# Kernel optimization log

Hardware: AMD Instinct MI355X
Metric: run time of the kernel (lower is better)

## Reference

```python
"""Hybrid parallel-head-group decoder layer (Hymba-style integration).

One layer = one adaLN-modulated pre-RMSNorm mixer sub-layer. A single combined
input projection feeds two head groups that read the same normalised input:
  A) chunked causal spatial-gating MLP (gMLP SGU, chunks of 128, per-head 128x128
     lower-triangular position-mixing matrices),
  B) DSA-style sparse attention: a lightning indexer (relu scores, per-query head
     weights) selects k = min(256, SEQ/4) causal keys per query, which are gathered
     and attended with GQA + QK-norm + shared T5 relative-position bias.
Each branch is widened Mamba-style with a SiLU gate path. Branch outputs are
RMS-normalised, gated, concatenated over head groups and sent through one output
projection; the residual update is gated by the adaLN gate.

Inputs:  x (BATCH, SEQ, D_MODEL) float32, c (BATCH, D_MODEL) float32, parameters.
Output:  (BATCH, SEQ, D_MODEL) float32.
"""
import math
import jax, jax.numpy as jnp
from jax import lax
import numpy as np

D_MODEL = 4096
BATCH = 4
SEQ = 2048
DEPTH = 1

MIX_WIDTH = D_MODEL
W_A = MIX_WIDTH // 2
W_B = MIX_WIDTH - W_A
CHUNK = 128
A_HEADS = 16
A_HEAD_DIM = W_A // A_HEADS
HEAD_DIM = 128
B_HEADS = W_B // HEAD_DIM
B_KV_HEADS = 4
B_GROUP = B_HEADS // B_KV_HEADS
IDX_HEADS = 32
IDX_DIM = 128
TOPK_MAX = 256
Q_BLOCK = 128
NUM_BUCKETS = 32
MAX_DISTANCE = 128
EPS = 1e-6
NEG = -1e30

IN_SPLITS = (W_A, W_A, W_A,
             W_B, B_KV_HEADS * HEAD_DIM, B_KV_HEADS * HEAD_DIM, W_B,
             IDX_HEADS * IDX_DIM, IDX_DIM, IDX_HEADS)
N_IN = sum(IN_SPLITS)


def rms_norm(x, g):
    xf = x.astype(jnp.float32)
    y = xf * lax.rsqrt(jnp.mean(xf * xf, axis=-1, keepdims=True) + EPS)
    return (y * g.astype(jnp.float32)).astype(x.dtype)


def layer_norm(x, g, b):
    xf = x.astype(jnp.float32)
    mu = jnp.mean(xf, axis=-1, keepdims=True)
    var = jnp.mean(jnp.square(xf - mu), axis=-1, keepdims=True)
    y = (xf - mu) * lax.rsqrt(var + EPS)
    return (y * g.astype(jnp.float32) + b.astype(jnp.float32)).astype(x.dtype)


def t5_bucket(dist):
    """Unidirectional T5 bucket of causal distance dist = t - s >= 0."""
    max_exact = NUM_BUCKETS // 2
    n = jnp.maximum(dist, 0)
    nf = jnp.maximum(n, 1).astype(jnp.float32)
    large = max_exact + (jnp.log(nf / max_exact) / math.log(MAX_DISTANCE / max_exact)
                         * (NUM_BUCKETS - max_exact)).astype(jnp.int32)
    large = jnp.minimum(large, NUM_BUCKETS - 1)
    return jnp.where(n < max_exact, n, large)


def chunked_sgu(u, v, ln_v_g, ln_v_b, w_s, b_s):
    """u, v: (B, S, W_A) -> (B, S, W_A); causal spatial gating within 128-chunks."""
    B, S, _ = u.shape
    u = jax.nn.gelu(u)
    v = layer_norm(jax.nn.gelu(v), ln_v_g, ln_v_b)
    n_chunks = S // CHUNK
    v = v.reshape(B, n_chunks, CHUNK, A_HEADS, A_HEAD_DIM)
    u = u.reshape(B, n_chunks, CHUNK, A_HEADS, A_HEAD_DIM)
    ws = w_s * jnp.tril(jnp.ones((CHUNK, CHUNK), w_s.dtype))[None]
    sp = jnp.einsum('hts,bnshc->bnthc', ws, v) + b_s.T[None, None, :, :, None]
    return (u * sp).reshape(B, S, W_A)


def sparse_attention(q, k, v, q_idx, k_idx, w_idx, rel_bias, k_sel):
    """q (B,S,HB,DH), k/v (B,S,KV,DH), q_idx (B,S,HI,DI), k_idx (B,S,DI), w_idx (B,S,HI)."""
    B, S = q.shape[:2]
    n_blocks = S // Q_BLOCK
    s_pos = jnp.arange(S)
    qg = q.reshape(B, S, B_KV_HEADS, B_GROUP, HEAD_DIM)
    gather = jax.vmap(lambda seq, ids: seq[ids])
    k_idx32 = k_idx.astype(jnp.float32)

    def block(i):
        t0 = i * Q_BLOCK
        qb = lax.dynamic_slice_in_dim(qg, t0, Q_BLOCK, axis=1)
        qib = lax.dynamic_slice_in_dim(q_idx, t0, Q_BLOCK, axis=1)
        wib = lax.dynamic_slice_in_dim(w_idx, t0, Q_BLOCK, axis=1)
        t_pos = t0 + jnp.arange(Q_BLOCK)
        dots = jnp.einsum('bqhd,bsd->bqhs', qib.astype(jnp.float32), k_idx32)
        score = jnp.einsum('bqh,bqhs->bqs', wib.astype(jnp.float32), jax.nn.relu(dots))
        causal = s_pos[None, :] <= t_pos[:, None]
        score = jnp.where(causal[None], score, -jnp.inf)
        _, sel = lax.top_k(score, k_sel)
        valid = sel <= t_pos[None, :, None]
        ks = gather(k, sel)
        vs = gather(v, sel)
        logits = jnp.einsum('bqgrd,bqkgd->bqgrk', qb, ks).astype(jnp.float32) * (HEAD_DIM ** -0.5)
        bias = rel_bias[t5_bucket(t_pos[None, :, None] - sel)].astype(jnp.float32)
        bias = bias.reshape(B, Q_BLOCK, k_sel, B_KV_HEADS, B_GROUP).transpose(0, 1, 3, 4, 2)
        logits = jnp.where(valid[:, :, None, None, :], logits + bias, NEG)
        p = jax.nn.softmax(logits, axis=-1).astype(vs.dtype)
        o = jnp.einsum('bqgrk,bqkgd->bqgrd', p, vs)
        return o.reshape(B, Q_BLOCK, W_B)

    out = lax.map(block, jnp.arange(n_blocks))
    return out.transpose(1, 0, 2, 3).reshape(B, S, W_B)


def hybrid_layer(x, c, w_ada, b_ada, norm_g, w_in, ln_v_g, ln_v_b, w_s, b_s,
                 q_norm_g, k_norm_g, out_norm_a_g, out_norm_b_g, w_out, rel_bias, k_sel):
    B, S, D = x.shape
    mod = jax.nn.silu(c) @ w_ada + b_ada
    shift, scale, gate = jnp.split(mod, 3, axis=-1)
    h = rms_norm(x, norm_g) * (1 + scale[:, None, :]) + shift[:, None, :]
    z = h @ w_in
    offs = np.cumsum(IN_SPLITS)[:-1].tolist()
    uA, vA, gA, qB, kB, vB, gB, qI, kI, wI = jnp.split(z, offs, axis=-1)
    yA = chunked_sgu(uA, vA, ln_v_g, ln_v_b, w_s, b_s)
    q = rms_norm(qB.reshape(B, S, B_HEADS, HEAD_DIM), q_norm_g)
    k = rms_norm(kB.reshape(B, S, B_KV_HEADS, HEAD_DIM), k_norm_g)
    v = vB.reshape(B, S, B_KV_HEADS, HEAD_DIM)
    q_idx = qI.reshape(B, S, IDX_HEADS, IDX_DIM)
    w_idx = wI * (IDX_HEADS ** -0.5 * IDX_DIM ** -0.5)
    yB = sparse_attention(q, k, v, q_idx, kI, w_idx, rel_bias, k_sel)
    yA = rms_norm(yA, out_norm_a_g) * jax.nn.silu(gA)
    yB = rms_norm(yB, out_norm_b_g) * jax.nn.silu(gB)
    y = jnp.concatenate([yA, yB], axis=-1) @ w_out
    return x + gate[:, None, :] * y


def setup_inputs(seed: int = 0) -> dict:
    key = jax.random.key(seed)
    ks = jax.random.split(key, 16)
    f = jnp.float32
    nrm = lambda k, shape: jax.random.normal(k, shape, f)
    return {
        "x": nrm(ks[0], (BATCH, SEQ, D_MODEL)),
        "c": nrm(ks[1], (BATCH, D_MODEL)),
        "w_ada": nrm(ks[2], (DEPTH, D_MODEL, 3 * D_MODEL)) * (0.5 * D_MODEL ** -0.5),
        "b_ada": nrm(ks[3], (DEPTH, 3 * D_MODEL)) * 0.01,
        "norm_g": 1.0 + 0.02 * nrm(ks[4], (DEPTH, D_MODEL)),
        "w_in": nrm(ks[5], (DEPTH, D_MODEL, N_IN)) * D_MODEL ** -0.5,
        "ln_v_g": 1.0 + 0.02 * nrm(ks[6], (DEPTH, W_A)),
        "ln_v_b": 0.02 * nrm(ks[7], (DEPTH, W_A)),
        "w_s": nrm(ks[8], (DEPTH, A_HEADS, CHUNK, CHUNK)) * (0.5 * CHUNK ** -0.5),
        "b_s": 1.0 + 0.1 * nrm(ks[9], (DEPTH, A_HEADS, CHUNK)),
        "q_norm_g": 1.0 + 0.02 * nrm(ks[10], (DEPTH, HEAD_DIM)),
        "k_norm_g": 1.0 + 0.02 * nrm(ks[11], (DEPTH, HEAD_DIM)),
        "rel_bias": 0.5 * nrm(ks[12], (NUM_BUCKETS, B_HEADS)),
        "out_norm_a_g": 1.0 + 0.02 * nrm(ks[13], (DEPTH, W_A)),
        "out_norm_b_g": 1.0 + 0.02 * nrm(ks[14], (DEPTH, W_B)),
        "w_out": nrm(ks[15], (DEPTH, MIX_WIDTH, D_MODEL)) * MIX_WIDTH ** -0.5,
    }


def reference(x, c, w_ada, b_ada, norm_g, w_in, ln_v_g, ln_v_b, w_s, b_s,
              q_norm_g, k_norm_g, rel_bias, out_norm_a_g, out_norm_b_g, w_out):
    k_sel = min(TOPK_MAX, x.shape[1] // 4)
    for l in range(DEPTH):
        x = hybrid_layer(x, c, w_ada[l], b_ada[l], norm_g[l], w_in[l], ln_v_g[l], ln_v_b[l],
                         w_s[l], b_s[l], q_norm_g[l], k_norm_g[l], out_norm_a_g[l],
                         out_norm_b_g[l], w_out[l], rel_bias, k_sel)
    return x
```

## Files before the change

kernel.hip:

```cpp
#include <hip/hip_runtime.h>
#include <hip/hip_cooperative_groups.h>
#include <cstdio>
#include <cstdint>
namespace cg = cooperative_groups;

#define LAS __attribute__((address_space(3)))
typedef _Float16 h8 __attribute__((ext_vector_type(8)));
typedef _Float16 h4 __attribute__((ext_vector_type(4)));
typedef _Float16 h2 __attribute__((ext_vector_type(2)));
typedef float f32x2 __attribute__((ext_vector_type(2)));
typedef float f32x4 __attribute__((ext_vector_type(4)));
typedef float f32x16 __attribute__((ext_vector_type(16)));
typedef unsigned u32x2 __attribute__((ext_vector_type(2)));
typedef unsigned u32x4 __attribute__((ext_vector_type(4)));

constexpr int NB = 4, SEQ = 2048, DM = 4096, NT = NB * SEQ;
constexpr int NZ = 15520, NZP = 15616;
constexpr int C_U = 0, C_V = 2048, C_GA = 4096, C_QB = 6144, C_KB = 8192, C_VB = 8704, C_GB = 9216, C_QI = 11264, C_KI = 15360, C_WI = 15488;
constexpr float EPS = 1e-6f;
constexpr int TOPK = 256;
constexpr int KSPLIT = 16;

constexpr size_t MiB = 1u << 20;
constexpr size_t WS_WTIN = 1 * MiB;
constexpr size_t WS_WTOUT = 123 * MiB;
constexpr size_t WS_H = 155 * MiB;
constexpr size_t WS_U = 219 * MiB;
constexpr size_t WS_V = 251 * MiB;
constexpr size_t WS_GA = 283 * MiB;
constexpr size_t WS_QB = 315 * MiB;
constexpr size_t WS_KB = 347 * MiB;
constexpr size_t WS_VV = 355 * MiB;
constexpr size_t WS_GB = 363 * MiB;
constexpr size_t WS_QI = 395 * MiB;
constexpr size_t WS_KI = 459 * MiB;
constexpr size_t WS_WI = 463 * MiB;
constexpr size_t WS_MODP = 464 * MiB;
constexpr size_t WS_MOD = 467 * MiB;
constexpr size_t WS_VSTAT = 468 * MiB;
constexpr size_t WS_MASK = 470 * MiB;
constexpr size_t WS_Y = 472 * MiB;
constexpr size_t WS_SSQA = 536 * MiB;
constexpr size_t WS_SSQB = 537 * MiB;
constexpr size_t WS_KN = 538 * MiB;
constexpr size_t WS_WS16 = 546 * MiB;
constexpr size_t WS_END = 547 * MiB;

constexpr int LDS_BYTES = 147456;
constexpr int LDS_X = 131072;

__device__ __forceinline__ float wave_sum(float v) {
#pragma unroll
    for (int o = 1; o < 64; o <<= 1) v += __shfl_xor(v, o);
    return v;
}
__device__ __forceinline__ float wave_max(float v) {
#pragma unroll
    for (int o = 1; o < 64; o <<= 1) v = fmaxf(v, __shfl_xor(v, o));
    return v;
}
constexpr float Y8_SA = 8.f, Y8_SB = 32.f, W8_S = 256.f;
__device__ __forceinline__ float clamp448(float v) { return __builtin_amdgcn_fmed3f(v, -448.f, 448.f); }
__device__ __forceinline__ unsigned pk_fp8x4(float a, float b, float c, float d) {
    int r = __builtin_amdgcn_cvt_pk_fp8_f32(clamp448(a), clamp448(b), 0, false); r = __builtin_amdgcn_cvt_pk_fp8_f32(clamp448(c), clamp448(d), r, true); return (unsigned)r; }
__device__ __forceinline__ unsigned pk_h2(float lo, float hi) { h2 v = {(_Float16)lo, (_Float16)hi}; return __builtin_bit_cast(unsigned, v); }
__device__ __forceinline__ float fast_exp(float x) { return __builtin_amdgcn_exp2f(x * 1.44269504089f); }
__device__ __forceinline__ float gelu_tanh(float x) {
    const float u = 1.5957691216f * (x + 0.044715f * x * x * x);
    return x * __builtin_amdgcn_rcpf(1.0f + fast_exp(-u));
}
__device__ __forceinline__ float relu1(float x) { float r; asm("v_max_f32 %0, 0, %1" : "=v"(r) : "v"(x)); return r; }
__device__ __forceinline__ float silu_f(float x) { return x * __builtin_amdgcn_rcpf(1.0f + fast_exp(-x)); }
__device__ __forceinline__ unsigned cvtpk_bf16(float lo, float hi) { unsigned r; asm volatile("v_cvt_pk_bf16_f32 %0, %1, %2" : "=v"(r) : "v"(lo), "v"(hi)); return r; }

namespace pg8 {
constexpr int BM = 256, BK = 64, HALF = 128, HTB = HALF * BK * 2, STAGE_BYTES = 8 * HTB, NXCD = 8, WGM = 8;
__host__ __device__ __forceinline__ int lds_byte(int r, int c) { const int st = (r >> 4) * 2 + (c >> 5), rr = r & 15, cc = c & 31, ob = rr * 64 + cc * 2; return st * 1024 + (ob ^ (((ob >> 9) & 1) << 5)); }
__host__ __device__ __forceinline__ void stage_rc(int b, int& R, int& C) { const int st = b / 1024, sb = b % 1024, swz = sb ^ (((sb >> 9) & 1) << 5); R = (st >> 1) * 16 + swz / 64; C = (st & 1) * 32 + (swz % 64) / 2; }
__host__ __device__ __forceinline__ int perm32(int rho) { const int n = rho >> 4, i = rho & 15; return 8 * (i >> 2) + 4 * n + (i & 3); }
typedef int i32x8 __attribute__((ext_vector_type(8)));
__device__ __forceinline__ i32x8 pg8_cat(h8 lo, h8 hi) { const u32x4 a = __builtin_bit_cast(u32x4, lo), b = __builtin_bit_cast(u32x4, hi); return (i32x8){(int)a.x, (int)a.y, (int)a.z, (int)a.w, (int)b.x, (int)b.y, (int)b.z, (int)b.w}; }
struct Unit { int pm, pn; };
struct Gemm { const void* A; const void* Bt; int M, N, K; };
struct StaticOrder {
    int nM, nN, nwg, G, c;
    __host__ __device__ void init(int M, int N, int G_, int c_) { nM = M / BM; nN = N / BM; nwg = nM * nN; G = G_; c = c_; }
    __host__ __device__ bool next(int i, Unit& u) const {
        const long L = (long)i * G + c; if (L >= nwg) return false;
        int wgid = (int)L; { const int q = nwg / NXCD, r = nwg % NXCD, xcd = wgid % NXCD, off = wgid / NXCD; wgid = (xcd < r ? xcd * (q + 1) : r * (q + 1) + (xcd - r) * q) + off; }
        const int nig = WGM * nN, gid = wgid / nig, fm = gid * WGM, gsz = (nM - fm) < WGM ? (nM - fm) : WGM;
        u.pm = fm + ((wgid % nig) % gsz); u.pn = (wgid % nig) / gsz; return true;
    }
};

template <class Epi, bool ALIGN_EPI = true, bool SP2 = true, bool FP8 = false>
__device__ __forceinline__ void gemm_phase(LAS unsigned char* lds, const Gemm g, const StaticOrder& S, const Epi& E) {
    const int tid = threadIdx.x, wid = __builtin_amdgcn_readfirstlane(tid >> 6), lane = tid & 63, wr = wid >> 2, wc = wid & 3, fr = lane & 15, fq = lane >> 4;
    const int K = g.K, RB = FP8 ? K : 2 * K  , nt = RB / 128;
    unsigned voffA[2], voffB[2];
#pragma unroll
    for (int i = 0; i < 2; ++i) { int R, C; stage_rc(tid * 16 + i * 8192, R, C); const int Rb = Epi::PERM ? ((R & ~31) + perm32(R & 31)) : R;
        voffA[i] = (unsigned)(R * RB + 2 * C); voffB[i] = (unsigned)(Rb * RB + 2 * C); }
    const size_t kstep = (size_t)(BK * 2);
    const size_t hstep = (size_t)HALF * RB;
    const size_t tstep = 2 * hstep;
    const unsigned ldsw = (unsigned)wid * 1024u;
    const int aoff = lds_byte(wr * 64 + fr, fq * 8), boff = lds_byte(wc * 32 + fr, fq * 8);
#define PG8_SA(b, h) (((b) * 2 + (h)) * HTB)
#define PG8_SB(b, h) ((4 + (b) * 2 + (h)) * HTB)
#define PG8_STAGE(bufoff, gbase, voff) do { _Pragma("unroll") for (int _i = 0; _i < 2; ++_i) { unsigned _v = (voff)[_i]; if constexpr (FP8) asm volatile("" : "+v"(_v)); \
        __builtin_amdgcn_global_load_lds((const unsigned*)((const char*)(gbase) + _v), (LAS unsigned*)(lds + (bufoff) + ldsw + _i * 8192), 16, 0, 0); } } while (0)
#define PG8_LDA(dst, b, h) do { _Pragma("unroll") for (int m = 0; m < 4; ++m) _Pragma("unroll") for (int k = 0; k < 2; ++k) dst[m][k] = *(const LAS h8*)(lds + PG8_SA(b, h) + aoff + m * 2048 + k * 1024); } while (0)
#define PG8_LDB(dst, b, h) do { _Pragma("unroll") for (int n = 0; n < 2; ++n) _Pragma("unroll") for (int k = 0; k < 2; ++k) dst[n][k] = *(const LAS h8*)(lds + PG8_SB(b, h) + boff + n * 2048 + k * 1024); } while (0)
#define PG8_MMA(ai, bj, At, Bt) do { __builtin_amdgcn_s_setprio(1); \
        if constexpr (FP8) { _Pragma("unroll") for (int m = 0; m < 4; ++m) _Pragma("unroll") for (int n = 0; n < 2; ++n) \
            acc[ai][bj][m][n] = __builtin_amdgcn_mfma_scale_f32_16x16x128_f8f6f4(pg8_cat(Bt[n][0], Bt[n][1]), pg8_cat(At[m][0], At[m][1]), acc[ai][bj][m][n], 0, 0, 0, 0x7F7F7F7F, 0, 0x7F7F7F7F); } \
        else { _Pragma("unroll") for (int m = 0; m < 4; ++m) _Pragma("unroll") for (int n = 0; n < 2; ++n) _Pragma("unroll") for (int k = 0; k < 2; ++k) \
            acc[ai][bj][m][n] = __builtin_amdgcn_mfma_f32_16x16x32_f16(Bt[n][k], At[m][k], acc[ai][bj][m][n], 0, 0, 0); } \
        __builtin_amdgcn_s_setprio(0); } while (0)
#define PG8_WAIT_V(n) asm volatile("s_waitcnt vmcnt(" #n ")" ::: "memory")
#define PG8_WAIT_L(n) asm volatile("s_waitcnt lgkmcnt(" #n ")" ::: "memory")
#define PG8_BAR __builtin_amdgcn_s_barrier()
#define PG8_SCHED __builtin_amdgcn_sched_barrier(0)
    Unit cur, nxt; int ui = 0;
    if (!S.next(0, cur)) return;
    f32x4 acc[2][2][4][2];
#pragma unroll
    for (int a = 0; a < 2; ++a)
#pragma unroll
        for (int b = 0; b < 2; ++b)
#pragma unroll
            for (int m = 0; m < 4; ++m)
#pragma unroll
                for (int n = 0; n < 2; ++n) acc[a][b][m][n] = (f32x4){0.f, 0.f, 0.f, 0.f};
    h8 At[4][2], B0[2][2], B1[2][2];
    const char* cA = (const char*)g.A + (size_t)cur.pm * tstep; const char* cB = (const char*)g.Bt + (size_t)cur.pn * tstep;
    if constexpr (Epi::HAS_MID) E.begin(cur, ui, lds);
    if constexpr (SP2) {
        PG8_STAGE(PG8_SB(0, 0), cB, voffB); PG8_STAGE(PG8_SB(0, 1), cB + hstep, voffB); PG8_STAGE(PG8_SA(0, 0), cA, voffA); PG8_STAGE(PG8_SA(0, 1), cA + hstep, voffA);
        if (wr == 1) PG8_BAR;
        PG8_WAIT_V(2); PG8_BAR;
        PG8_STAGE(PG8_SB(1, 0), cB + kstep, voffB); PG8_STAGE(PG8_SA(1, 0), cA + kstep, voffA); PG8_STAGE(PG8_SB(1, 1), cB + hstep + kstep, voffB);
        PG8_WAIT_V(6); PG8_BAR;
    } else {
        PG8_STAGE(PG8_SB(0, 0), cB, voffB); PG8_STAGE(PG8_SA(0, 0), cA, voffA); PG8_STAGE(PG8_SB(0, 1), cB + hstep, voffB); PG8_STAGE(PG8_SA(0, 1), cA + hstep, voffA);
        if (wr == 1) PG8_BAR;
        PG8_WAIT_V(4); PG8_BAR;
        PG8_STAGE(PG8_SB(1, 0), cB + kstep, voffB); PG8_STAGE(PG8_SA(1, 0), cA + kstep, voffA); PG8_STAGE(PG8_SB(1, 1), cB + hstep + kstep, voffB);
        PG8_WAIT_V(6); PG8_BAR;
    }
    for (;;) {
        const bool has_next = S.next(ui + 1, nxt);
        const char* nA = has_next ? (const char*)g.A + (size_t)nxt.pm * tstep : cA; const char* nB = has_next ? (const char*)g.Bt + (size_t)nxt.pn * tstep : cB;
        for (int t = 0; t < nt; t += 2) {
            const bool last = (t == nt - 2);
            const char* a1 = cA + (size_t)(t + 1) * kstep;
            const char* a2 = last ? nA : cA + (size_t)(t + 2) * kstep; const char* b2 = last ? nB : cB + (size_t)(t + 2) * kstep;
            const char* a3 = a2 + kstep; const char* b3 = b2 + kstep;
            if constexpr (Epi::HAS_MID) { if (t == nt / 2) E.mid(acc, ui, wr, fr, lds); }
            if constexpr (SP2) {
            PG8_LDB(B0, 0, 0); PG8_LDB(B1, 0, 1); PG8_SCHED; PG8_LDA(At, 0, 0); PG8_STAGE(PG8_SA(1, 1), a1 + hstep, voffA);
            PG8_WAIT_V(8); PG8_WAIT_L(0); PG8_BAR; PG8_MMA(0, 0, At, B0); PG8_MMA(0, 1, At, B1); PG8_BAR; PG8_SCHED;
            PG8_LDA(At, 0, 1); PG8_STAGE(PG8_SB(0, 0), b2, voffB); PG8_STAGE(PG8_SB(0, 1), b2 + hstep, voffB); PG8_STAGE(PG8_SA(0, 0), a2, voffA);
            PG8_WAIT_V(8); PG8_WAIT_L(0); PG8_BAR; PG8_MMA(1, 0, At, B0); PG8_MMA(1, 1, At, B1); PG8_BAR; PG8_SCHED;
            PG8_LDB(B0, 1, 0); PG8_LDB(B1, 1, 1); PG8_SCHED; PG8_LDA(At, 1, 0); PG8_STAGE(PG8_SA(0, 1), a2 + hstep, voffA);
            PG8_WAIT_V(8); PG8_WAIT_L(0); PG8_BAR; PG8_MMA(0, 0, At, B0); PG8_MMA(0, 1, At, B1); PG8_BAR; PG8_SCHED;
            PG8_LDA(At, 1, 1); PG8_STAGE(PG8_SB(1, 0), b3, voffB); PG8_STAGE(PG8_SB(1, 1), b3 + hstep, voffB); PG8_STAGE(PG8_SA(1, 0), a3, voffA);
            PG8_WAIT_V(8); PG8_WAIT_L(0); PG8_BAR; PG8_MMA(1, 0, At, B0); PG8_MMA(1, 1, At, B1); PG8_BAR; PG8_SCHED;
            } else {
            PG8_LDB(B0, 0, 0); PG8_SCHED; PG8_LDA(At, 0, 0); PG8_STAGE(PG8_SA(1, 1), a1 + hstep, voffA);
            PG8_WAIT_L(8); PG8_BAR; PG8_WAIT_L(0); PG8_MMA(0, 0, At, B0); PG8_BAR; PG8_SCHED;
            PG8_LDB(B1, 0, 1); PG8_STAGE(PG8_SB(0, 0), b2, voffB);
            PG8_BAR; PG8_WAIT_L(0); PG8_MMA(0, 1, At, B1); PG8_BAR;
            PG8_LDA(At, 0, 1); PG8_STAGE(PG8_SA(0, 0), a2, voffA);
            PG8_BAR; PG8_WAIT_L(0); PG8_MMA(1, 0, At, B0); PG8_BAR; PG8_SCHED;
            PG8_STAGE(PG8_SB(0, 1), b2 + hstep, voffB);
            PG8_WAIT_V(6); PG8_BAR; PG8_MMA(1, 1, At, B1); PG8_BAR;
            PG8_LDB(B0, 1, 0); PG8_SCHED; PG8_LDA(At, 1, 0); PG8_STAGE(PG8_SA(0, 1), a2 + hstep, voffA);
            PG8_WAIT_L(8); PG8_BAR; PG8_WAIT_L(0); PG8_MMA(0, 0, At, B0); PG8_BAR; PG8_SCHED;
            PG8_LDB(B1, 1, 1); PG8_STAGE(PG8_SB(1, 0), b3, voffB);
            PG8_BAR; PG8_WAIT_L(0); PG8_MMA(0, 1, At, B1); PG8_BAR;
            PG8_LDA(At, 1, 1); PG8_STAGE(PG8_SA(1, 0), a3, voffA);
            PG8_BAR; PG8_WAIT_L(0); PG8_MMA(1, 0, At, B0); PG8_BAR; PG8_SCHED;
            PG8_STAGE(PG8_SB(1, 1), b3 + hstep, voffB);
            PG8_WAIT_V(6); PG8_BAR; PG8_MMA(1, 1, At, B1); PG8_BAR;
                    }
        }
        if constexpr (ALIGN_EPI) { if (wr == 0) PG8_BAR; }
        E(acc, cur, ui, wr, wc, fr, fq, lds);
        if constexpr (Epi::HAS_AFTER) E.after_unit(ui);
        if (!has_next) break;
#pragma unroll
        for (int a = 0; a < 2; ++a)
#pragma unroll
            for (int b = 0; b < 2; ++b)
#pragma unroll
                for (int m = 0; m < 4; ++m)
#pragma unroll
                    for (int n = 0; n < 2; ++n) acc[a][b][m][n] = (f32x4){0.f, 0.f, 0.f, 0.f};
        cur = nxt; cA = nA; cB = nB; ++ui;
        if constexpr (Epi::HAS_MID) E.begin(cur, ui, lds);
        if constexpr (ALIGN_EPI) { if (wr == 1) PG8_BAR; }
    }
    PG8_WAIT_V(0);
    if constexpr (!ALIGN_EPI) { if (wr == 0) PG8_BAR; }
    PG8_BAR;
#undef PG8_SA
#undef PG8_SB
#undef PG8_STAGE
#undef PG8_LDA
#undef PG8_LDB
#undef PG8_MMA
#undef PG8_WAIT_V
#undef PG8_WAIT_L
#undef PG8_BAR
#undef PG8_SCHED
}
}

struct EpiZ {
    static constexpr bool PERM = true, HAS_MID = false, HAS_AFTER = true;
    unsigned char* ws; float* WI; f32x2* VSTAT; unsigned* done5;
    __device__ __forceinline__ void begin(const pg8::Unit&, int, LAS unsigned char*) const {}
    __device__ __forceinline__ void mid(f32x4 (&)[2][2][4][2], int, int, int, LAS unsigned char*) const {}
    __device__ __forceinline__ void after_unit(int ui) const {
        if (ui == 5) {
            asm volatile("s_waitcnt vmcnt(0)" ::: "memory");
            __syncthreads();
            if (threadIdx.x == 0) {
                __builtin_amdgcn_fence(__ATOMIC_RELEASE, "agent");
                asm volatile("s_waitcnt vmcnt(0)" ::: "memory");
                __hip_atomic_fetch_add(done5, 1u, __ATOMIC_RELAXED, __HIP_MEMORY_SCOPE_AGENT);
            }
        }
    }
    __device__ __forceinline__ void operator()(const f32x4 (&acc)[2][2][4][2], const pg8::Unit& u, int, int wr, int wc, int fr, int fq, LAS unsigned char*) const {
        const int pn = u.pn;
        const int kind = pn < 16 ? 1 : ((pn < 24 || (pn >= 36 && pn < 44)) ? 2 : 0);
        const bool stats = (pn >= 8 && pn < 16);
        const bool blocked = pn < 24;
        size_t base; int ld, cofs;
        if (pn < 8) { base = WS_U; ld = 0; cofs = pn * 256; }
        else if (pn < 16) { base = WS_V; ld = 0; cofs = (pn - 8) * 256; }
        else if (pn < 24) { base = WS_GA; ld = 0; cofs = (pn - 16) * 256; }
        else if (pn < 32) { base = WS_QB; ld = 2048; cofs = (pn - 24) * 256; }
        else if (pn < 34) { base = WS_KB; ld = 512; cofs = (pn - 32) * 256; }
        else if (pn < 36) { base = WS_VV; ld = 512; cofs = (pn - 34) * 256; }
        else if (pn < 44) { base = WS_GB; ld = 2048; cofs = (pn - 36) * 256; }
        else if (pn < 60) { base = WS_QI; ld = 4096; cofs = (pn - 44) * 256; }
        else { base = WS_KI; ld = 128; cofs = 0; }
        _Float16* dst = (_Float16*)(ws + base);
        const int row0 = u.pm * 256 + wr * 64 + fr, cl = wc * 32 + 8 * fq;
#pragma unroll
        for (int ai = 0; ai < 2; ++ai)
#pragma unroll
            for (int m = 0; m < 4; ++m) {
                const int row = row0 + ai * 128 + m * 16;
                float s1 = 0.f, s2 = 0.f;
#pragma unroll
                for (int bj = 0; bj < 2; ++bj) {
                    float v[8];
#pragma unroll
                    for (int j = 0; j < 4; ++j) { v[j] = acc[ai][bj][m][0][j]; v[4 + j] = acc[ai][bj][m][1][j]; }
                    if (kind == 1) {
#pragma unroll
                        for (int j = 0; j < 8; ++j) v[j] = gelu_tanh(v[j]);
                    } else if (kind == 2) {
#pragma unroll
                        for (int j = 0; j < 8; ++j) v[j] = silu_f(v[j]);
                    }
                    if (stats) {
#pragma unroll
                        for (int j = 0; j < 8; ++j) { s1 += v[j]; s2 += v[j] * v[j]; }
                    }
                    u32x4 w;
                    if (pn == 34 || pn == 35) { w.x = cvtpk_bf16(v[0], v[1]); w.y = cvtpk_bf16(v[2], v[3]); w.z = cvtpk_bf16(v[4], v[5]); w.w = cvtpk_bf16(v[6], v[7]); }
                    else { w.x = pk_h2(v[0], v[1]); w.y = pk_h2(v[2], v[3]); w.z = pk_h2(v[4], v[5]); w.w = pk_h2(v[6], v[7]); }
                    if (blocked) {
                        const int head = (cofs >> 7) + bj;
                        *(u32x4*)(dst + ((size_t)((row >> 7) * 16 + head) * 128 + (row & 127)) * 128 + cl) = w;
                    } else if (pn < 60) {
                        *(u32x4*)(dst + (size_t)row * ld + cofs + bj * 128 + cl) = w;
                    } else if (bj == 0) {
                        *(u32x4*)(dst + (size_t)row * 128 + cl) = w;
                    } else if (wc == 0) {
                        float* wp = WI + (size_t)row * 32 + 8 * fq;
                        *(f32x4*)wp = (f32x4){v[0], v[1], v[2], v[3]} * 0.015625f;
                        *(f32x4*)(wp + 4) = (f32x4){v[4], v[5], v[6], v[7]} * 0.015625f;
                    }
                }
                if (stats) {
                    s1 += __shfl_xor(s1, 16); s1 += __shfl_xor(s1, 32);
                    s2 += __shfl_xor(s2, 16); s2 += __shfl_xor(s2, 32);
                    if (fq == 0) VSTAT[(size_t)row * 32 + (pn - 8) * 4 + wc] = (f32x2){s1, s2};
                }
            }
    }
};

struct EpiOut {
    static constexpr bool PERM = false, HAS_MID = true, HAS_AFTER = false;
    const float* x; float* out; const float* mod; const float* ssqa; const float* ssqb;
    __device__ __forceinline__ void begin(const pg8::Unit& u, int ui, LAS unsigned char* lds) const {
        const int tid = threadIdx.x;
        if (tid < 256) {
            const int row = u.pm * 256 + tid;
            const f32x4* pa = (const f32x4*)(ssqa + (size_t)row * 16);
            f32x4 a0 = pa[0], a1 = pa[1], a2 = pa[2], a3 = pa[3];
            const f32x4* pb = (const f32x4*)(ssqb + (size_t)row * 16);
            f32x4 b0 = pb[0], b1 = pb[1], b2 = pb[2], b3 = pb[3];
            b0 = (b0 + b1) + (b2 + b3);
            a0 = (a0 + a1) + (a2 + a3);
            const float sa = (a0[0] + a0[1]) + (a0[2] + a0[3]), sb = (b0[0] + b0[1]) + (b0[2] + b0[3]);
            const float ra = 1.0f / sqrtf(sa * (1.0f / 2048.0f) + EPS), rb = 1.0f / sqrtf(sb * (1.0f / 2048.0f) + EPS);
            LAS f32x2* F = (LAS f32x2*)(lds + LDS_X) + (ui & 1) * 256;
            F[tid] = (f32x2){(ra * Y8_SB) / (rb * Y8_SA), rb * (1.0f / (Y8_SB * W8_S))};
        }
    }
    __device__ __forceinline__ void mid(f32x4 (&acc)[2][2][4][2], int ui, int wr, int fr, LAS unsigned char* lds) const {
        asm volatile("" : "+v"(fr));
        const LAS f32x2* F = (const LAS f32x2*)(lds + LDS_X) + (ui & 1) * 256;
#pragma unroll
        for (int ai = 0; ai < 2; ++ai)
#pragma unroll
            for (int m = 0; m < 4; ++m) {
                const float r = F[ai * 128 + wr * 64 + m * 16 + fr].x;
#pragma unroll
                for (int bj = 0; bj < 2; ++bj)
#pragma unroll
                    for (int n = 0; n < 2; ++n) acc[ai][bj][m][n] = acc[ai][bj][m][n] * r;
            }
    }
    __device__ __forceinline__ void operator()(const f32x4 (&acc)[2][2][4][2], const pg8::Unit& u, int ui, int wr, int wc, int fr, int fq, LAS unsigned char* lds) const {
        asm volatile("" : "+v"(fr), "+v"(fq));
        const LAS f32x2* F = (const LAS f32x2*)(lds + LDS_X) + (ui & 1) * 256;
        const int b = u.pm >> 3;
        const int col0 = u.pn * 256 + wc * 32 + 4 * fq;
        f32x4 gv[2][2];
#pragma unroll
        for (int bj = 0; bj < 2; ++bj)
#pragma unroll
            for (int n = 0; n < 2; ++n) gv[bj][n] = *(const f32x4*)(mod + (size_t)b * 3 * DM + 2 * DM + col0 + bj * 128 + n * 16);
        f32x4 xa[2][2], xb[2][2];
#define EPO_LOAD(dst, g_) do { const int rl_ = ((g_) >> 2) * 128 + wr * 64 + ((g_) & 3) * 16 + fr; const size_t off_ = (size_t)(u.pm * 256 + rl_) * DM + col0; \
        _Pragma("unroll") for (int bj = 0; bj < 2; ++bj) _Pragma("unroll") for (int n = 0; n < 2; ++n) dst[bj][n] = *(const f32x4*)(x + off_ + bj * 128 + n * 16); } while (0)
#define EPO_STORE(src, g_) do { const int rl_ = ((g_) >> 2) * 128 + wr * 64 + ((g_) & 3) * 16 + fr; const size_t off_ = (size_t)(u.pm * 256 + rl_) * DM + col0; const float rb_ = F[rl_].y; \
        _Pragma("unroll") for (int bj = 0; bj < 2; ++bj) _Pragma("unroll") for (int n = 0; n < 2; ++n) \
            __builtin_nontemporal_store(src[bj][n] + gv[bj][n] * (acc[(g_) >> 2][bj][(g_) & 3][n] * rb_), (f32x4*)(out + off_ + bj * 128 + n * 16)); } while (0)
        EPO_LOAD(xa, 0);
        EPO_LOAD(xb, 1); EPO_STORE(xa, 0); asm volatile("" ::: "memory");
        EPO_LOAD(xa, 2); EPO_STORE(xb, 1); asm volatile("" ::: "memory");
        EPO_LOAD(xb, 3); EPO_STORE(xa, 2); asm volatile("" ::: "memory");
        EPO_LOAD(xa, 4); EPO_STORE(xb, 3); asm volatile("" ::: "memory");
        EPO_LOAD(xb, 5); EPO_STORE(xa, 4); asm volatile("" ::: "memory");
        EPO_LOAD(xa, 6); EPO_STORE(xb, 5); asm volatile("" ::: "memory");
        EPO_LOAD(xb, 7); EPO_STORE(xa, 6); asm volatile("" ::: "memory");
        EPO_STORE(xb, 7);
#undef EPO_LOAD
#undef EPO_STORE
    }
};


namespace att {
typedef short bf16x8 __attribute__((ext_vector_type(8)));
typedef short s16x4 __attribute__((ext_vector_type(4)));
#define ATT_KSWZ(row, colB) ((row) * 256 + ((colB) ^ (((row) & 7) << 4)))
#define ATT_SBAR() __builtin_amdgcn_sched_barrier(0)
__device__ __forceinline__ int crow(int r, int hi) { return (r & 3) + 8 * (r >> 2) + 4 * hi; }
__device__ __forceinline__ int v_st(int k, int c) { const int kk = (k & ~0xC) | ((k & 4) << 1) | ((k & 8) >> 1); return ((kk >> 3) * 4 + (c >> 5)) * 512 + ((kk & 7) * 32 + (c & 31)) * 2; }
__device__ __forceinline__ int v_rd_base(int lane) { return ((lane & 3) << 3) | (((lane >> 2) & 3) << 6) | (((lane >> 4) & 1) << 5) | (((lane >> 5) & 1) << 8); }
constexpr int v_rd_off(int d0, int ks, int half) { return d0 * 512 + ks * 4096 + half * 2048; }
template <int OFF> __device__ __forceinline__ s16x4 tr_read(int vb) {
    s16x4 r; asm volatile("ds_read_b64_tr_b16 %0, %1 offset:%2" : "=&v"(r) : "v"(vb), "i"(OFF) : "memory"); return r;
}
template <int D0> __device__ __forceinline__ void pv_one(f32x16& od, int vb, bf16x8 pa0, bf16x8 pa1, bf16x8 pa2, bf16x8 pa3) {
    const s16x4 l0 = tr_read<v_rd_off(D0, 0, 0)>(vb), h0 = tr_read<v_rd_off(D0, 0, 1)>(vb), l1 = tr_read<v_rd_off(D0, 1, 0)>(vb), h1 = tr_read<v_rd_off(D0, 1, 1)>(vb);
    const s16x4 l2 = tr_read<v_rd_off(D0, 2, 0)>(vb), h2 = tr_read<v_rd_off(D0, 2, 1)>(vb), l3 = tr_read<v_rd_off(D0, 3, 0)>(vb), h3 = tr_read<v_rd_off(D0, 3, 1)>(vb);
    asm volatile("s_waitcnt lgkmcnt(0)" ::: "memory"); ATT_SBAR();
#define ATT_PK(L, H) (bf16x8){L[0], L[1], L[2], L[3], H[0], H[1], H[2], H[3]}
    od = __builtin_amdgcn_mfma_f32_32x32x16_bf16(pa0, ATT_PK(l0, h0), od, 0, 0, 0);
    od = __builtin_amdgcn_mfma_f32_32x32x16_bf16(pa1, ATT_PK(l1, h1), od, 0, 0, 0);
    od = __builtin_amdgcn_mfma_f32_32x32x16_bf16(pa2, ATT_PK(l2, h2), od, 0, 0, 0);
    od = __builtin_amdgcn_mfma_f32_32x32x16_bf16(pa3, ATT_PK(l3, h3), od, 0, 0, 0);
#undef ATT_PK
}
__device__ __forceinline__ void qkt(f32x16& p0, f32x16& p1, const LAS unsigned char* Ks, const h8* qr, int r32, int hi) {
#pragma unroll
    for (int r = 0; r < 16; ++r) { p0[r] = 0.f; p1[r] = 0.f; }
#pragma unroll
    for (int d0 = 0; d0 < 8; ++d0) { const int cb = (d0 * 16 + hi * 8) * 2;
        const h8 b0 = *(const LAS h8*)(Ks + ATT_KSWZ(r32, cb));
        const h8 b1 = *(const LAS h8*)(Ks + ATT_KSWZ(32 + r32, cb));
        p0 = __builtin_amdgcn_mfma_f32_32x32x16_f16(b0, qr[d0], p0, 0, 0, 0);
        p1 = __builtin_amdgcn_mfma_f32_32x32x16_f16(b1, qr[d0], p1, 0, 0, 0); }
}
constexpr int L_V = 0, L_K = 32768, L_MSK = 65536, L_LI = L_MSK + 64 * 66 * 4, L_DT = L_LI + 1024, L_BK = L_DT + 4096, L_GQK = L_BK + 512, L_RB = L_GQK + 512, L_END = L_RB + 2048;
}


#define XB_TMO      128
#define XB_XCNT(j)  (256  + 64 * (j))
#define XB_XSUB(j)  (1280 + 64 * (j))
#define XB_XGEN(j)  (2304 + 64 * (j))
#define XB_TOP      3328
#define XB_TOPGEN   3392
#define XCD_BAR_WORDS 3456
#define XB_SPIN_CAP (1u << 18)
__device__ __forceinline__ unsigned xb_ld(unsigned* p)              { return __hip_atomic_load(p, __ATOMIC_RELAXED, __HIP_MEMORY_SCOPE_AGENT); }
__device__ __forceinline__ unsigned xb_add(unsigned* p, unsigned v) { return __hip_atomic_fetch_add(p, v, __ATOMIC_RELAXED, __HIP_MEMORY_SCOPE_AGENT); }
__device__ __forceinline__ unsigned xb_xcc_id() { return (unsigned)__builtin_amdgcn_s_getreg((3 << 11) | 20) & 0xFu; }
#define XB_SPIN(cond, bar) do { unsigned _sp = 0; while (cond) { __builtin_amdgcn_s_sleep(1); \
    if ((++_sp & 255u) == 0u) { if (xb_ld(&(bar)[XB_TMO])) break; if (_sp > XB_SPIN_CAP) { atomicAdd(&(bar)[XB_TMO], 1u); break; } } } } while (0)
struct XcdBarrier { unsigned* bar; unsigned x; volatile LAS unsigned* st; };
__device__ __forceinline__ XcdBarrier xcd_barrier_post(unsigned* bar, volatile LAS unsigned* st) {
    XcdBarrier b; b.bar = bar; b.x = xb_xcc_id(); b.st = st;
    if (threadIdx.x == 0) (void)xb_add(&bar[XB_XCNT(b.x)], 1u);
    return b;
}
__device__ __forceinline__ void xcd_barrier_complete(unsigned* bar, unsigned x, unsigned& nloc, unsigned& nx) {
    const unsigned G = gridDim.x * gridDim.y * gridDim.z;
    unsigned sum, cnt, mine, sp = 0u;
    for (;;) {
        sum = 0u; cnt = 0u; mine = 0u;
#pragma unroll
        for (unsigned j = 0; j < 16; ++j) { const unsigned c = xb_ld(&bar[XB_XCNT(j)]); sum += c; cnt += (c > 0u) ? 1u : 0u; mine = (j == x) ? c : mine; }
        if (sum == G) break;
        __builtin_amdgcn_s_sleep(1);
        if ((++sp & 255u) == 0u) { if (xb_ld(&bar[XB_TMO])) break; if (sp > XB_SPIN_CAP) { atomicAdd(&bar[XB_TMO], 1u); break; } }
    }
    nloc = mine > 0u ? mine : 1u; nx = cnt > 0u ? cnt : 1u;
}
__device__ __forceinline__ void xcd_barrier(const XcdBarrier& b) {
    asm volatile("s_waitcnt vmcnt(0)" ::: "memory");
    __syncthreads();
    if (threadIdx.x == 0) {
        unsigned* bar = b.bar;
        __builtin_amdgcn_s_waitcnt(0);
        unsigned nloc = b.st[0], nx = b.st[1];
        if (nloc == 0u) { xcd_barrier_complete(bar, b.x, nloc, nx); b.st[0] = nloc; b.st[1] = nx; }
        const unsigned old = xb_add(&bar[XB_XSUB(b.x)], 1u);
        const unsigned gen = old / nloc;
        if (old + 1u == (gen + 1u) * nloc) {
            __builtin_amdgcn_fence(__ATOMIC_RELEASE, "agent");
            asm volatile("s_waitcnt vmcnt(0)" ::: "memory");
            const unsigned og = xb_add(&bar[XB_TOP], 1u);
            const unsigned tg = og / nx;
            if (og + 1u == (tg + 1u) * nx) xb_add(&bar[XB_TOPGEN], 1u);
            else XB_SPIN(xb_ld(&bar[XB_TOPGEN]) == tg, bar);
            __builtin_amdgcn_fence(__ATOMIC_ACQUIRE, "agent");
            xb_add(&bar[XB_XGEN(b.x)], 1u);
            asm volatile("s_waitcnt vmcnt(0)" ::: "memory");
        } else {
            XB_SPIN(xb_ld(&bar[XB_XGEN(b.x)]) == gen, bar);
            __builtin_amdgcn_fence(__ATOMIC_ACQUIRE, "agent");
            asm volatile("s_waitcnt vmcnt(0)" ::: "memory");
        }
    }
    __syncthreads();
}

__device__ __forceinline__ void topk_select(unsigned (&uk)[32], int t, unsigned* mrow, int lane, LAS unsigned* cb) {
    if (t + 1 <= TOPK) {
#pragma unroll 4
        for (int i = 0; i < 32; ++i) {
            const unsigned long long m = __ballot(64 * i + lane <= t);
            if (lane == 0) *(u32x2*)(mrow + 2 * i) = (u32x2){(unsigned)m, (unsigned)(m >> 32)};
        }
        return;
    }
#define TK_COUNT(cand_, cnt_) do { int c0_ = 0, c1_ = 0; \
        _Pragma("unroll") for (int i = 0; i < 32; i += 2) { c0_ += (uk[i] >= (cand_)) ? 1 : 0; c1_ += (uk[i + 1] >= (cand_)) ? 1 : 0; } \
        int c_ = c0_ + c1_; \
        c_ += __builtin_amdgcn_update_dpp(0, c_, 0xB1, 0xF, 0xF, false); c_ += __builtin_amdgcn_update_dpp(0, c_, 0x4E, 0xF, 0xF, false); \
        c_ += __builtin_amdgcn_update_dpp(0, c_, 0x141, 0xF, 0xF, false); c_ += __builtin_amdgcn_update_dpp(0, c_, 0x140, 0xF, 0xF, false); \
        cnt_ = __builtin_amdgcn_readlane(c_, 0) + __builtin_amdgcn_readlane(c_, 16) + __builtin_amdgcn_readlane(c_, 32) + __builtin_amdgcn_readlane(c_, 48); } while (0)
    unsigned M = 0u;
#pragma unroll
    for (int i = 0; i < 32; ++i) M = uk[i] > M ? uk[i] : M;
#pragma unroll
    for (int o = 1; o < 64; o <<= 1) { const unsigned v = (unsigned)__shfl_xor((int)M, o); M = v > M ? v : M; }
    M = (unsigned)__builtin_amdgcn_readfirstlane((int)M);
    unsigned T = 0u; bool exact = false; int bit = 31;
    int cnt_lo = 1 << 30, cnt_hi = 0;
#pragma unroll 1
    for (int nb = 8; nb >= 5; --nb) {
        const unsigned P = M & ~((1u << (32 - nb)) - 1u);
        int cnt; TK_COUNT(P, cnt);
        if (cnt >= TOPK) { T = P; bit = 31 - nb; cnt_lo = cnt; exact = (cnt == TOPK); break; }
    }
#pragma unroll 1
    for (; bit >= 0 && !exact && cnt_lo - cnt_hi > 64; --bit) {
        const unsigned cand = T | (1u << bit);
        int cnt; TK_COUNT(cand, cnt);
        if (cnt >= TOPK) { T = cand; cnt_lo = cnt; } else cnt_hi = cnt;
        if (cnt == TOPK) exact = true;
    }
#undef TK_COUNT
    if (!exact && bit >= 0) {
        const unsigned top = T >> (bit + 1);
        int base = 0;
#pragma unroll
        for (int i = 0; i < 32; ++i) {
            const bool al = (uk[i] >> (bit + 1)) == top;
            const unsigned long long m = __ballot(al);
            if (m) {
                if (al) cb[base + (int)__builtin_amdgcn_mbcnt_hi((unsigned)(m >> 32), __builtin_amdgcn_mbcnt_lo((unsigned)m, 0u))] = uk[i];
                base += __popcll(m);
            }
        }
        asm volatile("s_waitcnt lgkmcnt(0)" ::: "memory");
        const unsigned key = (lane < base) ? cb[lane] : 0u;
        const int r = TOPK - cnt_hi;
#pragma unroll 1
        for (int b = bit; b >= 0; --b) {
            const unsigned cand = T | (1u << b);
            if (__popcll(__ballot(key >= cand)) >= r) T = cand;
        }
        exact = (cnt_hi + __popcll(__ballot(key >= T)) == TOPK);
    }
    asm volatile("" : "+v"(T));
    if (exact) {
#pragma unroll
        for (int i = 0; i < 32; ++i) {
            const unsigned long long m = __ballot(uk[i] >= T);
            if (lane == 0) *(u32x2*)(mrow + 2 * i) = (u32x2){(unsigned)m, (unsigned)(m >> 32)};
        }
    } else {
        int cgt = 0;
#pragma unroll
        for (int i = 0; i < 32; ++i) cgt += __popcll(__ballot(uk[i] > T));
        int need = TOPK - cgt;
#pragma unroll 1
        for (int i = 0; i < 32; ++i) {
            unsigned ui = 0u;
#pragma unroll
            for (int q = 0; q < 32; ++q) ui = (q == i) ? uk[q] : ui;
            const unsigned long long gt = __ballot(ui > T);
            unsigned long long eq = __ballot(ui == T);
            int ce = __popcll(eq);
            while (ce > need) { eq &= ~(1ull << (63 - __clzll(eq))); --ce; }
            need -= ce;
            const unsigned long long m = gt | eq;
            if (lane == 0) *(u32x2*)(mrow + 2 * i) = (u32x2){(unsigned)m, (unsigned)(m >> 32)};
        }
    }
}

struct GmlpPar { const float* ln_v_g; const float* ln_v_b; const float* b_s; const float* out_norm_a_g; };
__device__ __forceinline__ void gmlp_unit(int un, const _Float16* UBl, const _Float16* VBl, const _Float16* GABl, const _Float16* WS16, const f32x2* VSTAT, unsigned char* Y, float* SSQA,
                                          const GmlpPar a, LAS unsigned char* lds, int tid, int lane, int wave) {
    LAS _Float16* vnT = (LAS _Float16*)lds;
    LAS float* sp = (LAS float*)(lds + 34816);
    LAS float* mu = (LAS float*)(lds + 34816 + 67584);
    const int r32 = lane & 31, hi = lane >> 5, tb = wave >> 1, chalf = wave & 1;
    const int hh = un & 15, nchk = (un >> 4) & 15, b = un >> 8;
    const int tok0 = b * SEQ + nchk * 128, c0 = hh * 128;
    const size_t tile = (size_t)((b * 16 + nchk) * 16 + hh) * 16384;
    const int tq = tid >> 5, cq = tid & 31;
    const int stt = tid >> 2, spart = tid & 3;
    f32x2 stv[8];
    { const f32x2* vp = VSTAT + (size_t)(tok0 + stt) * 32 + spart * 8;
#pragma unroll
      for (int q = 0; q < 8; ++q) stv[q] = vp[q]; }
    const int vcc = (tid & 15) * 8;
    h8 gvv[4];
#pragma unroll
    for (int p = 0; p < 4; ++p) gvv[p] = __builtin_nontemporal_load((const h8*)(VBl + tile + ((p * 512 + tid) >> 4) * 128 + vcc));
    const f32x4 lg0 = *(const f32x4*)(a.ln_v_g + c0 + vcc), lg1 = *(const f32x4*)(a.ln_v_g + c0 + vcc + 4);
    const f32x4 lb0 = *(const f32x4*)(a.ln_v_b + c0 + vcc), lb1 = *(const f32x4*)(a.ln_v_b + c0 + vcc + 4);
    h8 wfr[8];
    { const _Float16* wp = WS16 + ((size_t)hh * 128 + 32 * tb + r32) * 128 + 8 * hi;
#pragma unroll
      for (int kk = 0; kk < 8; ++kk) wfr[kk] = (kk <= 2 * tb + 1) ? *(const h8*)(wp + 16 * kk) : (h8){0, 0, 0, 0, 0, 0, 0, 0}; }
    h4 gu[8], gg[8]; float bsv[8];
#pragma unroll
    for (int i = 0; i < 8; ++i) { const int tt = tq * 8 + i; gu[i] = __builtin_nontemporal_load((const h4*)(UBl + tile + tt * 128 + 4 * cq)); gg[i] = __builtin_nontemporal_load((const h4*)(GABl + tile + tt * 128 + 4 * cq)); bsv[i] = a.b_s[hh * 128 + tt]; }
    const f32x4 og = *(const f32x4*)(a.out_norm_a_g + c0 + 4 * cq);
    __syncthreads();
    {
        float s1 = 0.f, s2 = 0.f;
#pragma unroll
        for (int q = 0; q < 8; ++q) { s1 += stv[q].x; s2 += stv[q].y; }
        s1 += __shfl_xor(s1, 1); s1 += __shfl_xor(s1, 2); s2 += __shfl_xor(s2, 1); s2 += __shfl_xor(s2, 2);
        const float mean = s1 * (1.0f / 2048.0f), var = fmaxf(s2 * (1.0f / 2048.0f) - mean * mean, 0.f);
        if (spart == 0) { mu[stt] = mean; mu[128 + stt] = 1.0f / sqrtf(var + EPS); }
    }
    __syncthreads();
#pragma unroll
    for (int p = 0; p < 4; ++p) {
        const int s_ = (p * 512 + tid) >> 4;
        const float m_ = mu[s_], r_ = mu[128 + s_];
#pragma unroll
        for (int q = 0; q < 4; ++q) {
            vnT[(vcc + q) * 136 + s_] = (_Float16)(((float)gvv[p][q] - m_) * r_ * lg0[q] + lb0[q]);
            vnT[(vcc + 4 + q) * 136 + s_] = (_Float16)(((float)gvv[p][4 + q] - m_) * r_ * lg1[q] + lb1[q]);
        }
    }
    __syncthreads();
    {
        f32x16 acc0, acc1;
#pragma unroll
        for (int r = 0; r < 16; ++r) { acc0[r] = 0.f; acc1[r] = 0.f; }
        const LAS _Float16* bp = vnT + (chalf * 64 + r32) * 136 + 8 * hi;
#pragma unroll
        for (int kk = 0; kk < 8; ++kk) {
            if (kk <= 2 * tb + 1) {
                const h8 b0 = *(const LAS h8*)(bp + 16 * kk), b1 = *(const LAS h8*)(bp + 32 * 136 + 16 * kk);
                acc0 = __builtin_amdgcn_mfma_f32_32x32x16_f16(wfr[kk], b0, acc0, 0, 0, 0);
                acc1 = __builtin_amdgcn_mfma_f32_32x32x16_f16(wfr[kk], b1, acc1, 0, 0, 0);
            }
        }
#pragma unroll
        for (int r = 0; r < 16; ++r) {
            const int tt = 32 * tb + (r & 3) + 8 * (r >> 2) + 4 * hi;
            sp[tt * 132 + chalf * 64 + r32] = acc0[r]; sp[tt * 132 + chalf * 64 + 32 + r32] = acc1[r];
        }
    }
    __syncthreads();
#pragma unroll
    for (int i = 0; i < 8; ++i) {
        const int tt = tq * 8 + i; const size_t row = (size_t)(tok0 + tt);
        const f32x4 spv = *(const LAS f32x4*)(sp + tt * 132 + 4 * cq);
        f32x4 y; float ss = 0.f;
#pragma unroll
        for (int q = 0; q < 4; ++q) { y[q] = (float)gu[i][q] * (spv[q] + bsv[i]); ss += y[q] * y[q]; y[q] = y[q] * og[q] * (float)gg[i][q]; }
#pragma unroll
        for (int o = 1; o < 32; o <<= 1) ss += __shfl_xor(ss, o);
        if (cq == 0) SSQA[row * 16 + hh] = ss;
        *(unsigned*)(Y + row * DM + c0 + 4 * cq) = pk_fp8x4(y[0] * Y8_SA, y[1] * Y8_SA, y[2] * Y8_SA, y[3] * Y8_SA);
    }
}

struct Args {
    const float* x; const float* c; const float* w_ada; const float* b_ada; const float* norm_g; const float* w_in; const float* ln_v_g; const float* ln_v_b;
    const float* w_s; const float* b_s; const float* q_norm_g; const float* k_norm_g; const float* rel_bias; const float* out_norm_a_g; const float* out_norm_b_g; const float* w_out;
    float* out; unsigned char* ws; int ph_lo, ph_hi;
};

__device__ __forceinline__ void p0_transpose_item(const float* W, int K, int N, _Float16* WT, LAS float* scr, int kb, int nb, int lane) {
    const int k0 = 64 * kb, n0 = 32 * nb;
    const int c = lane & 7;
    if (n0 >= N) {
#pragma unroll
        for (int j = 0; j < 4; ++j) { const int n = (lane >> 3) + 8 * j; *(u32x4*)(WT + (size_t)(n0 + n) * K + k0 + 8 * c) = (u32x4){0u, 0u, 0u, 0u}; }
        return;
    }
#pragma unroll 8
    for (int i = 0; i < 32; ++i) { const int kk = 2 * i + (lane >> 5); scr[kk * 33 + (lane & 31)] = __builtin_nontemporal_load(W + (size_t)(k0 + kk) * N + n0 + (lane & 31)); }
    asm volatile("s_waitcnt lgkmcnt(0)" ::: "memory");
#pragma unroll
    for (int j = 0; j < 4; ++j) { const int n = (lane >> 3) + 8 * j; const LAS float* s = scr + (8 * c) * 33 + n;
        u32x4 o; o.x = pk_h2(s[0 * 33], s[1 * 33]); o.y = pk_h2(s[2 * 33], s[3 * 33]); o.z = pk_h2(s[4 * 33], s[5 * 33]); o.w = pk_h2(s[6 * 33], s[7 * 33]);
        *(u32x4*)(WT + (size_t)(n0 + n) * K + k0 + 8 * c) = o; }
    asm volatile("s_waitcnt lgkmcnt(0)" ::: "memory");
}
__device__ __forceinline__ void p0_transpose_item_f8(const float* W, int K, int N, unsigned char* WT, LAS float* scr, int kb, int nb, int lane) {
    const int k0 = 64 * kb, n0 = 32 * nb;
    const int c = lane & 7;
#pragma unroll 8
    for (int i = 0; i < 32; ++i) { const int kk = 2 * i + (lane >> 5); scr[kk * 33 + (lane & 31)] = __builtin_nontemporal_load(W + (size_t)(k0 + kk) * N + n0 + (lane & 31)); }
    asm volatile("s_waitcnt lgkmcnt(0)" ::: "memory");
#pragma unroll
    for (int j = 0; j < 4; ++j) { const int n = (lane >> 3) + 8 * j; const LAS float* s = scr + (8 * c) * 33 + n;
        u32x2 o; o.x = pk_fp8x4(s[0 * 33] * W8_S, s[1 * 33] * W8_S, s[2 * 33] * W8_S, s[3 * 33] * W8_S); o.y = pk_fp8x4(s[4 * 33] * W8_S, s[5 * 33] * W8_S, s[6 * 33] * W8_S, s[7 * 33] * W8_S);
        *(u32x2*)(WT + (size_t)(n0 + n) * K + k0 + 8 * c) = o; }
    asm volatile("s_waitcnt lgkmcnt(0)" ::: "memory");
}

__global__ void __launch_bounds__(512, 2) fwd_kernel(Args a) {
    extern __shared__ __attribute__((aligned(16))) unsigned char lds_raw[];
    LAS unsigned char* lds = (LAS unsigned char*)lds_raw;
    cg::grid_group grid = cg::this_grid();
    const int tid = threadIdx.x, lane = tid & 63, wave = __builtin_amdgcn_readfirstlane(tid >> 6);
    const int G = gridDim.x, blk = blockIdx.x;
    const int gw = blk * 8 + wave, NGW = G * 8;
    unsigned char* ws = a.ws;
    _Float16* WTin = (_Float16*)(ws + WS_WTIN); unsigned char* WTout = ws + WS_WTOUT;
    _Float16* H = (_Float16*)(ws + WS_H); unsigned char* Y = ws + WS_Y;
    const _Float16* UBl = (const _Float16*)(ws + WS_U); const _Float16* VBl = (const _Float16*)(ws + WS_V); const _Float16* GABl = (const _Float16*)(ws + WS_GA);
    const _Float16* QBm = (const _Float16*)(ws + WS_QB); const _Float16* KBm = (const _Float16*)(ws + WS_KB); const _Float16* VVm = (const _Float16*)(ws + WS_VV);
    const _Float16* GBm = (const _Float16*)(ws + WS_GB); const _Float16* QIm = (const _Float16*)(ws + WS_QI); const _Float16* KIm = (const _Float16*)(ws + WS_KI);
    float* WI = (float*)(ws + WS_WI); float* MODP = (float*)(ws + WS_MODP); float* MOD = (float*)(ws + WS_MOD);
    f32x2* VSTAT = (f32x2*)(ws + WS_VSTAT); unsigned* MASK = (unsigned*)(ws + WS_MASK);
    float* SSQA = (float*)(ws + WS_SSQA); float* SSQB = (float*)(ws + WS_SSQB);
    const int lo = a.ph_lo, hi = a.ph_hi;
    const int gmlp_pre = (G == 256) ? 768 : 0;
#ifndef PHMASK
#define PHMASK 63
#endif
#define IN(k) (((PHMASK >> (k)) & 1) && lo <= (k) && (k) < hi)
    volatile LAS unsigned* xbw = (volatile LAS unsigned*)(lds + LDS_X + 8192);
    if (tid < 4) xbw[tid] = 0u;
    __syncthreads();
    const XcdBarrier xbar = xcd_barrier_post((unsigned*)ws, xbw);
    if (a.ph_lo < 0) grid.sync();
#define SEAM(k) do { if (IN(k) && IN((k) + 1)) xcd_barrier(xbar); } while (0)

    if (IN(0)) {
        LAS float* sc = (LAS float*)lds;
        for (int i = tid; i < NB * DM; i += 512) sc[i] = silu_f(a.c[i]);
        __syncthreads();
        LAS float* scr = (LAS float*)(lds + 65536 + wave * 8704);
        constexpr int N_ADA = 96 * KSPLIT;
        constexpr int N_TIN = 64 * (NZP / 32), N_TOUT = 64 * (DM / 32), N_WS = 16 * 128;
        for (int it = gw; it < N_ADA + N_TIN + N_TOUT + N_WS; it += NGW) {
            if (it < N_ADA) {
                const int jb = it % 96, ks = it / 96, j0 = jb * 128 + 2 * lane, k0 = ks * (DM / KSPLIT);
                f32x2 acc[NB];
#pragma unroll
                for (int b = 0; b < NB; ++b) acc[b] = (f32x2){0.f, 0.f};
                const float* wp = a.w_ada + (size_t)k0 * (3 * DM) + j0;
#pragma unroll 8
                for (int k = 0; k < DM / KSPLIT; ++k) {
                    const f32x2 w = __builtin_nontemporal_load((const f32x2*)(wp + (size_t)k * (3 * DM)));
#pragma unroll
                    for (int b = 0; b < NB; ++b) acc[b] += w * sc[b * DM + k0 + k];
                }
#pragma unroll
                for (int b = 0; b < NB; ++b) *(f32x2*)(MODP + ((size_t)ks * NB + b) * (3 * DM) + j0) = acc[b];
            } else if (it < N_ADA + N_TIN) {
                const int r = it - N_ADA; p0_transpose_item(a.w_in, DM, NZ, WTin, scr, r / (NZP / 32), r % (NZP / 32), lane);
            } else if (it < N_ADA + N_TIN + N_TOUT) {
                const int r = it - N_ADA - N_TIN; p0_transpose_item_f8(a.w_out, DM, DM, WTout, scr, r / (DM / 32), r % (DM / 32), lane);
            } else {
                const int r = it - N_ADA - N_TIN - N_TOUT, tt = r & 127;
                const f32x2 w = *(const f32x2*)(a.w_s + (size_t)r * 128 + 2 * lane);
                *(unsigned*)((_Float16*)(ws + WS_WS16) + (size_t)r * 128 + 2 * lane) = pk_h2(2 * lane <= tt ? w.x : 0.f, 2 * lane + 1 <= tt ? w.y : 0.f);
            }
        }
    }
    SEAM(0);

    if (IN(1)) {
        {
            const int per = (NB * 3 * DM) / G;
            for (int i = tid; i < per; i += 512) {
                const int e = blk * per + i, b = e / (3 * DM), j = e % (3 * DM);
                float s = a.b_ada[j];
                for (int ks = 0; ks < KSPLIT; ++ks) s += MODP[((size_t)ks * NB + b) * (3 * DM) + j];
                MOD[e] = s;
            }
        }
        const int rows_per = NT / G;
        const int b = (blk * rows_per) / SEQ;
        LAS float* sh = (LAS float*)lds;
#pragma unroll 1
        for (int j4 = tid; j4 < 2 * DM / 4; j4 += 512) {
            f32x4 pv[KSPLIT];
#pragma unroll
            for (int ks = 0; ks < KSPLIT; ++ks) pv[ks] = *(const f32x4*)(MODP + ((size_t)ks * NB + b) * (3 * DM) + 4 * j4);
            f32x4 s4 = *(const f32x4*)(a.b_ada + 4 * j4);
#pragma unroll
            for (int ks = 0; ks < KSPLIT; ++ks) s4 += pv[ks];
            if (4 * j4 >= DM) s4 = (s4 + 1.0f) * *(const f32x4*)(a.norm_g + 4 * j4 - DM);
            *(LAS f32x4*)(sh + 4 * j4) = s4;
        }
        __syncthreads();
#pragma unroll 1
        for (int r = wave; r < rows_per; r += 8) {
            const int row = blk * rows_per + r;
            asm volatile("" ::: "memory");
            const f32x4* xr = (const f32x4*)(a.x + (size_t)row * DM) + lane;
            f32x4 v[16]; float ss = 0.f;
#pragma unroll
            for (int j = 0; j < 16; ++j) { v[j] = __builtin_nontemporal_load(xr + 64 * j); ss += (v[j].x * v[j].x + v[j].y * v[j].y) + (v[j].z * v[j].z + v[j].w * v[j].w); }
            const float rstd = 1.0f / sqrtf(wave_sum(ss) * (1.0f / DM) + EPS);
            u32x2* o8 = (u32x2*)(H + (size_t)row * DM) + lane;
#pragma unroll
            for (int j = 0; j < 16; ++j) {
                const int col = 256 * j + 4 * lane;
                const f32x4 sf = *(const LAS f32x4*)(sh + col), sc = *(const LAS f32x4*)(sh + DM + col);
                const f32x4 hv = v[j] * rstd * sc + sf;
                u32x2 w; w.x = pk_h2(hv.x, hv.y); w.y = pk_h2(hv.z, hv.w); o8[64 * j] = w;
                if ((j & 3) == 3) asm volatile("" ::: "memory");
            }
        }
    }
    SEAM(1);

    if (IN(2)) {
        pg8::Gemm g{H, WTin, NT, NZP, DM}; pg8::StaticOrder S; S.init(NT, NZP, G, blk);
        unsigned* done5 = (unsigned*)ws + XCD_BAR_WORDS;
        EpiZ E{ws, WI, VSTAT, done5};
        pg8::gemm_phase<EpiZ>(lds, g, S, E);
        if (gmlp_pre > 0 && blk >= G - gmlp_pre / 8) {
            if (tid == 0) {
                unsigned sp_ = 0;
                while (__hip_atomic_load(done5, __ATOMIC_RELAXED, __HIP_MEMORY_SCOPE_AGENT) < (unsigned)G) { __builtin_amdgcn_s_sleep(2); if (++sp_ > (1u << 22)) break; }
                __builtin_amdgcn_fence(__ATOMIC_ACQUIRE, "agent");
                asm volatile("s_waitcnt vmcnt(0)" ::: "memory");
            }
            __syncthreads();
            const GmlpPar gp{a.ln_v_g, a.ln_v_b, a.b_s, a.out_norm_a_g};
            const int u0 = (blk - (G - gmlp_pre / 8)) * 8;
            for (int k = 0; k < 8; ++k) gmlp_unit(u0 + k, UBl, VBl, GABl, (const _Float16*)(ws + WS_WS16), VSTAT, Y, SSQA, gp, lds, tid, lane, wave);
        }
    }
    SEAM(2);

    if (IN(3)) {
        {
            _Float16* KNw = (_Float16*)(ws + WS_KN);
            constexpr int KN_IT = NT / 2048;
            int lane_k = lane; asm volatile("" : "+v"(lane_k));
            h8 kv[KN_IT];
#pragma unroll
            for (int i = 0; i < KN_IT; ++i) { const int tok = gw + i * NGW; kv[i] = (tok < NT) ? __builtin_nontemporal_load((const h8*)(KBm + (size_t)tok * 512 + 8 * lane_k)) : (h8){0, 0, 0, 0, 0, 0, 0, 0}; }
#pragma unroll
            for (int i = 0; i < KN_IT; ++i) {
                const int tok = gw + i * NGW;
                float f[8], ss = 0.f;
#pragma unroll
                for (int j = 0; j < 8; ++j) { f[j] = (float)kv[i][j]; ss += f[j] * f[j]; }
                ss += __shfl_xor(ss, 1); ss += __shfl_xor(ss, 2); ss += __shfl_xor(ss, 4); ss += __shfl_xor(ss, 8);
                const float rk = 1.0f / sqrtf(ss * (1.0f / 128.0f) + EPS);
                u32x4 w; w.x = pk_h2(f[0] * rk, f[1] * rk); w.y = pk_h2(f[2] * rk, f[3] * rk); w.z = pk_h2(f[4] * rk, f[5] * rk); w.w = pk_h2(f[6] * rk, f[7] * rk);
                if (tok < NT) *(u32x4*)(KNw + (size_t)tok * 512 + 8 * lane_k) = w;
            }
            for (int tok = gw + KN_IT * NGW; tok < NT; tok += NGW) {
                const h8 k8 = *(const h8*)(KBm + (size_t)tok * 512 + 8 * lane_k);
                float f[8], ss = 0.f;
#pragma unroll
                for (int j = 0; j < 8; ++j) { f[j] = (float)k8[j]; ss += f[j] * f[j]; }
                ss += __shfl_xor(ss, 1); ss += __shfl_xor(ss, 2); ss += __shfl_xor(ss, 4); ss += __shfl_xor(ss, 8);
                const float rk = 1.0f / sqrtf(ss * (1.0f / 128.0f) + EPS);
                u32x4 w; w.x = pk_h2(f[0] * rk, f[1] * rk); w.y = pk_h2(f[2] * rk, f[3] * rk); w.z = pk_h2(f[4] * rk, f[5] * rk); w.w = pk_h2(f[6] * rk, f[7] * rk);
                *(u32x4*)(KNw + (size_t)tok * 512 + 8 * lane_k) = w;
            }
        }
        {
            LAS unsigned char* ring = lds;
            LAS float* scw = (LAS float*)(lds + 65536) + wave * SEQ;
            const int r32 = lane & 31, hi = lane >> 5;
            unsigned voffI[2];
#pragma unroll
            for (int i = 0; i < 2; ++i) { const int Gn = (wave * 2 + i) * 64 + lane, row = Gn >> 4, cg = (Gn & 15) ^ (row & 15); voffI[i] = (unsigned)(row * 128 + cg * 8); }
            for (int un = blk; un < 512; un += G) {
                const int jj = un & 255, b = 2 * (jj >> 7) + (un >> 8), qb = (un >> 8) ? 127 - (jj & 127) : (jj & 127);
                const int q0 = 16 * qb, tA = q0 + 2 * wave, tB = tA + 1;
                const int ngr = (q0 + 15) / 64 + 1;
                const size_t tokA = (size_t)b * SEQ + tA;
                const _Float16* kib = KIm + (size_t)b * SEQ * 128;
                h8 qaA[8], qaB[8]; float wA[16], wB[16];
                {
                    int r32_p = r32, hi_p = hi; asm volatile("" : "+v"(r32_p), "+v"(hi_p));
                    const _Float16* qp = QIm + tokA * 4096 + r32_p * 128 + 8 * hi_p;
#pragma unroll
                    for (int kk = 0; kk < 8; ++kk) { qaA[kk] = __builtin_nontemporal_load((const h8*)(qp + 16 * kk)); qaB[kk] = __builtin_nontemporal_load((const h8*)(qp + 4096 + 16 * kk)); }
                    const float* wp = WI + tokA * 32 + 4 * hi_p;
#pragma unroll
                    for (int r = 0; r < 16; ++r) { wA[r] = wp[(r & 3) + 8 * (r >> 2)]; wB[r] = wp[32 + (r & 3) + 8 * (r >> 2)]; }
                }
                float scB[32];
#pragma unroll
                for (int i = 0; i < 32; ++i) scB[i] = 0.f;
                __syncthreads();
#define IDX_DMA(c_) do { _Pragma("unroll") for (int i_ = 0; i_ < 2; ++i_) \
        __builtin_amdgcn_global_load_lds((const unsigned*)(kib + (size_t)(64 * (c_)) * 128 + voffI[i_]), (LAS unsigned*)(ring + ((c_) & 3) * 16384 + (wave * 2 + i_) * 1024), 16, 0, 0); } while (0)
                IDX_DMA(0); if (1 < ngr) IDX_DMA(1); if (2 < ngr) IDX_DMA(2);
                const bool grpY = wave >= 4;
                f32x16 aA0, aB0, aA1, aB1;
                int cpend = -1;
#define IDX_EPI(cc_) do { \
                    float sa = 0.f, sb = 0.f, sc1 = 0.f, sd = 0.f; \
                    _Pragma("unroll") for (int r = 0; r < 16; ++r) {     \
                        sa = __builtin_fmaf(wA[r], relu1(aA0[r]), sa); sb = __builtin_fmaf(wB[r], relu1(aB0[r]), sb); \
                        sc1 = __builtin_fmaf(wA[r], relu1(aA1[r]), sc1); sd = __builtin_fmaf(wB[r], relu1(aB1[r]), sd); } \
                      \
                    const float mineA = (lane < 32) ? sa : sc1, othA = (lane < 32) ? sc1 : sa; \
                    const float mineB = (lane < 32) ? sb : sd, othB = (lane < 32) ? sd : sb; \
                    const float totA = mineA + __shfl_xor(othA, 32), totB = mineB + __shfl_xor(othB, 32); \
                    scw[64 * (cc_) + lane] = totA; \
                    _Pragma("unroll") for (int i = 0; i < 32; ++i) scB[i] = (i == (cc_)) ? totB : scB[i]; \
                } while (0)
#pragma unroll 1
                for (int c = 0; c < ngr; ++c) {
                    const int rem = ngr - 1 - c;
                    if (rem >= 2) asm volatile("s_waitcnt vmcnt(4)" ::: "memory"); else if (rem == 1) asm volatile("s_waitcnt vmcnt(2)" ::: "memory"); else asm volatile("s_waitcnt vmcnt(0)" ::: "memory");
                    __builtin_amdgcn_s_barrier();
                    asm volatile("" ::: "memory");
                    if (c + 3 < ngr) IDX_DMA(c + 3);
                    if (grpY && cpend >= 0) { IDX_EPI(cpend); cpend = -1; }
                    if (64 * c <= tB) {
                        const LAS unsigned char* rb = ring + (c & 3) * 16384;
                        const LAS unsigned char* rp0 = rb + r32 * 256;
                        h8 f0[8], f1[8];
#pragma unroll
                        for (int kk = 0; kk < 8; ++kk) { f0[kk] = *(const LAS h8*)(rp0 + (((2 * kk + hi) ^ (r32 & 15)) << 4)); f1[kk] = *(const LAS h8*)(rp0 + 8192 + (((2 * kk + hi) ^ (r32 & 15)) << 4)); }
#pragma unroll
                        for (int r = 0; r < 16; ++r) { aA0[r] = 0.f; aB0[r] = 0.f; aA1[r] = 0.f; aB1[r] = 0.f; }
                        __builtin_amdgcn_s_setprio(1);
#pragma unroll
                        for (int kk = 0; kk < 8; ++kk) {
                            aA0 = __builtin_amdgcn_mfma_f32_32x32x16_f16(qaA[kk], f0[kk], aA0, 0, 0, 0);
                            aB0 = __builtin_amdgcn_mfma_f32_32x32x16_f16(qaB[kk], f0[kk], aB0, 0, 0, 0);
                        }
#pragma unroll
                        for (int kk = 0; kk < 8; ++kk) {
                            aA1 = __builtin_amdgcn_mfma_f32_32x32x16_f16(qaA[kk], f1[kk], aA1, 0, 0, 0);
                            aB1 = __builtin_amdgcn_mfma_f32_32x32x16_f16(qaB[kk], f1[kk], aB1, 0, 0, 0);
                        }
                        __builtin_amdgcn_s_setprio(0);
                        if (grpY) cpend = c; else IDX_EPI(c);
                    }
                }
                if (grpY && cpend >= 0) IDX_EPI(cpend);
#undef IDX_EPI
#undef IDX_DMA
                {
                    unsigned uk[32];
                    int lane_o = lane; asm volatile("" : "+v"(lane_o));
                    const LAS float* sl = scw + lane_o;
#pragma unroll
                    for (int i = 0; i < 32; ++i) { const unsigned bits = __float_as_uint(sl[64 * i]); uk[i] = (64 * i + lane_o <= tA) ? ((bits & 0x80000000u) ? ~bits : (bits | 0x80000000u)) : 0u; }
                    asm volatile("s_waitcnt lgkmcnt(0)" ::: "memory");
                    topk_select(uk, tA, MASK + tokA * 64, lane_o, (LAS unsigned*)scw);
#pragma unroll
                    for (int i = 0; i < 32; ++i) { const unsigned bits = __float_as_uint(scB[i]); uk[i] = (64 * i + lane_o <= tB) ? ((bits & 0x80000000u) ? ~bits : (bits | 0x80000000u)) : 0u; }
                    topk_select(uk, tB, MASK + (tokA + 1) * 64, lane_o, (LAS unsigned*)scw);
                }
            }
        }
        __syncthreads();
        {
            const GmlpPar gp{a.ln_v_g, a.ln_v_b, a.b_s, a.out_norm_a_g};
            for (int un = gmlp_pre + blk; un < NB * 16 * 16; un += G) gmlp_unit(un, UBl, VBl, GABl, (const _Float16*)(ws + WS_WS16), VSTAT, Y, SSQA, gp, lds, tid, lane, wave);
        }
    }
    SEAM(3);

    if (IN(4)) {
        using namespace att;
        const int r32 = lane & 31, hi = lane >> 5, hr = wave & 3, qh = wave >> 2;
        LAS unsigned char* V_lds = lds + L_V; LAS unsigned char* K_lds = lds + L_K;
        LAS unsigned* mask_l = (LAS unsigned*)(lds + L_MSK); LAS float* li_l = (LAS float*)(lds + L_LI) + wave * 32;
        LAS float* dtab = (LAS float*)(lds + L_DT); LAS int* bucket = (LAS int*)(lds + L_BK);
        const _Float16* KN = (const _Float16*)(ws + WS_KN);
        const int vb0 = (int)(uintptr_t)V_lds + v_rd_base(lane);
        unsigned voffV[2], voffK[2];
#pragma unroll
        for (int i = 0; i < 2; ++i) {
            const int Gn = (wave * 2 + i) * 64 + lane;
            const int kk = ((Gn >> 7) << 3) | ((Gn >> 2) & 7), c = ((Gn >> 5) & 3) * 32 + (Gn & 3) * 8;
            const int k = (kk & ~0xC) | ((kk & 4) << 1) | ((kk & 8) >> 1);
            voffV[i] = (unsigned)(k * 512 + c);
            const int row = Gn >> 4, cg = (Gn & 15) ^ (row & 7);
            voffK[i] = (unsigned)(row * 512 + cg * 8);
        }
        LAS float* gqk_l = (LAS float*)(lds + L_GQK); LAS float* rb_l = (LAS float*)(lds + L_RB);
        if (tid < 128) {
            const int n = tid; int bk;
            if (n < 16) bk = n; else { bk = 16 + (int)(logf((float)n / 16.0f) / 2.0794415416798357f * 16.0f); bk = bk < 31 ? bk : 31; }
            bucket[n] = bk;
            gqk_l[n] = a.q_norm_g[n] * a.k_norm_g[n] * (1.44269504089f * 0.08838834764831845f);
        }
        rb_l[tid] = a.rel_bias[tid];
        for (int cu0 = blk; cu0 < 256; cu0 += G) {
            const int cu = (G == 256) ? (((cu0 & 7) * 2 + (cu0 >> 7)) * 16 + ((cu0 >> 3) & 15)) : cu0;
            const int bg = cu >> 4, b = bg >> 2, g = bg & 3, ci = cu & 15;
            const int h = 4 * g + hr;
            __syncthreads();
            int tid_o = tid; asm volatile("" : "+v"(tid_o));
            for (int i = tid_o; i < 1024; i += 512) {
                const int hh = i >> 8, dist = (i & 255) - 64;
                float v = 0.f;
                if (dist >= 0 && dist < 113) v = (rb_l[bucket[dist] * 16 + 4 * g + hh] - rb_l[31 * 16 + 4 * g + hh]) * 1.44269504089f;
                dtab[i] = v;
            }
            const _Float16* Kh = KN + (size_t)b * SEQ * 512 + g * 128; const _Float16* Vh = VVm + (size_t)b * SEQ * 512 + g * 128;
#pragma unroll 1
            for (int uu = 0; uu < 2; ++uu) {
                const int qb = uu == 0 ? (31 - ci) : ci;
                const int NTL = qb + 1;
                const int ql = 32 * qh + r32, t = 64 * qb + ql;
#define ATT_DMA(bf, k0) do { _Pragma("unroll") for (int i_ = 0; i_ < 2; ++i_) { \
        __builtin_amdgcn_global_load_lds((const unsigned*)(Vh + (size_t)(k0) * 512 + voffV[i_]), (LAS unsigned*)(V_lds + (bf) * 16384 + (wave * 2 + i_) * 1024), 16, 0, 0); \
        __builtin_amdgcn_global_load_lds((const unsigned*)(Kh + (size_t)(k0) * 512 + voffK[i_]), (LAS unsigned*)(K_lds + (bf) * 16384 + (wave * 2 + i_) * 1024), 16, 0, 0); } } while (0)
                __syncthreads();
                ATT_DMA(0, 0);
                {
                    const unsigned* mg = MASK + ((size_t)b * SEQ + 64 * qb) * 64;
                    int tid_m = tid; asm volatile("" : "+v"(tid_m));
#pragma unroll
                    for (int p = 0; p < 2; ++p) { const int e = p * 512 + tid_m; const u32x4 w = *(const u32x4*)(mg + e * 4); const int q = e >> 4, wq = (e & 15) * 4;
                        LAS unsigned* d = mask_l + q * 66 + wq; *(LAS u32x2*)d = (u32x2){w.x, w.y}; *(LAS u32x2*)(d + 2) = (u32x2){w.z, w.w}; }
                }
                h8 qr[8];
                {
                    int hi_p = hi, t_p = t; asm volatile("" : "+v"(hi_p), "+v"(t_p));
                    const _Float16* qp = QBm + ((size_t)b * SEQ + t_p) * 2048 + h * 128 + 8 * hi_p;
                    float ss = 0.f;
#pragma unroll
                    for (int d0 = 0; d0 < 8; ++d0) { qr[d0] = __builtin_nontemporal_load((const h8*)(qp + 16 * d0));
#pragma unroll
                        for (int j = 0; j < 8; ++j) { const float f = (float)qr[d0][j]; ss += f * f; } }
                    ss += __shfl_xor(ss, 32);
                    const float rs = 1.0f / sqrtf(ss * (1.0f / 128.0f) + EPS);
#pragma unroll
                    for (int d0 = 0; d0 < 8; ++d0) {
                        const f32x4 g0 = *(const LAS f32x4*)(gqk_l + 16 * d0 + 8 * hi_p), g1 = *(const LAS f32x4*)(gqk_l + 16 * d0 + 8 * hi_p + 4);
                        h8 o8;
#pragma unroll
                        for (int j = 0; j < 4; ++j) { o8[j] = (_Float16)((float)qr[d0][j] * rs * g0[j]); o8[4 + j] = (_Float16)((float)qr[d0][4 + j] * rs * g1[j]); }
                        qr[d0] = o8;
                    }
                }
                f32x16 o[4];
#pragma unroll
                for (int d = 0; d < 4; ++d)
#pragma unroll
                    for (int r = 0; r < 16; ++r) o[d][r] = 0.f;
                float lsum = 0.f;
                const LAS unsigned* mq = mask_l + ql * 66;
                __syncthreads();
#define ATT_PK4(P, BASE, OUT) do { unsigned a0 = cvtpk_bf16(P[BASE + 0], P[BASE + 1]), a1 = cvtpk_bf16(P[BASE + 2], P[BASE + 3]); \
        unsigned b0 = cvtpk_bf16(P[BASE + 4], P[BASE + 5]), b1 = cvtpk_bf16(P[BASE + 6], P[BASE + 7]); \
        auto r0 = __builtin_amdgcn_permlane32_swap(a0, b0, false, false); auto r1 = __builtin_amdgcn_permlane32_swap(a1, b1, false, false); \
        u32x4 w = {r0[0], r1[0], r0[1], r1[1]}; OUT = __builtin_bit_cast(bf16x8, w); } while (0)
#define ATT_TILE(BF, J) do { \
                    const int j_ = (J); \
                    if (j_ + 1 < NTL) ATT_DMA((BF) ^ 1, 64 * (j_ + 1)); \
                    f32x16 p0, p1; \
                    qkt(p0, p1, K_lds + (BF) * 16384, qr, r32, hi); \
                    { \
                        const u32x2 mw = *(const LAS u32x2*)(mq + 2 * j_); \
                        const unsigned w0 = mw.x >> (4 * hi), w1 = mw.y >> (4 * hi); \
                        if (j_ >= NTL - 3) { \
                            const LAS float* dt = dtab + hr * 256 + (t - 64 * j_ + 64 - 4 * hi - 63); \
                            _Pragma("unroll") for (int r = 0; r < 16; ++r) { const int c = (r & 3) + 8 * (r >> 2); p0[r] += dt[63 - c]; p1[r] += dt[63 - c - 32]; } \
                        } \
                        _Pragma("unroll") for (int r = 0; r < 16; ++r) { \
                            const int c = (r & 3) + 8 * (r >> 2); \
                            const float e0 = __builtin_amdgcn_exp2f(p0[r]), e1 = __builtin_amdgcn_exp2f(p1[r]); \
                            p0[r] = ((w0 >> c) & 1u) ? e0 : 0.f; p1[r] = ((w1 >> c) & 1u) ? e1 : 0.f; \
                            lsum += p0[r] + p1[r]; \
                        } \
                    } \
                    bf16x8 pa0, pa1, pa2, pa3; \
                    ATT_PK4(p0, 0, pa0); ATT_PK4(p0, 8, pa1); ATT_PK4(p1, 0, pa2); ATT_PK4(p1, 8, pa3); \
                    ATT_SBAR(); \
                    const int vb = vb0 + (BF) * 16384; \
                    pv_one<0>(o[0], vb, pa0, pa1, pa2, pa3); pv_one<1>(o[1], vb, pa0, pa1, pa2, pa3); pv_one<2>(o[2], vb, pa0, pa1, pa2, pa3); pv_one<3>(o[3], vb, pa0, pa1, pa2, pa3); \
                    __syncthreads(); \
                } while (0)
                {
                    int j = 0;
#pragma unroll 1
                    for (; j + 1 < NTL; j += 2) { ATT_TILE(0, j); ATT_TILE(1, j + 1); }
                    if (j < NTL) ATT_TILE(0, j);
                }
#undef ATT_TILE
                int t_e = 64 * qb + 32 * qh, r32_e = r32, hi_e = hi; asm volatile("" : "+v"(t_e), "+v"(r32_e), "+v"(hi_e));
                lsum += __shfl_xor(lsum, 32);
                if (hi_e == 0) li_l[r32_e] = lsum;
                asm volatile("s_waitcnt lgkmcnt(0)" ::: "memory");
                LAS _Float16* ot = (LAS _Float16*)(lds + L_V) + wave * 4096;
#pragma unroll
                for (int r = 0; r < 16; ++r) {
                    const int qrow = crow(r, hi_e);
                    const float rl = __builtin_amdgcn_rcpf(li_l[qrow]);
                    float ssq = 0.f;
#pragma unroll
                    for (int d0 = 0; d0 < 4; ++d0) { const float ov = o[d0][r] * rl; ssq += ov * ov; ot[qrow * 128 + 32 * d0 + r32_e] = (_Float16)ov; }
#pragma unroll
                    for (int of = 1; of < 32; of <<= 1) ssq += __shfl_xor(ssq, of);
                    if (r32_e == 0) SSQB[((size_t)b * SEQ + t_e + qrow) * 16 + h] = ssq;
                }
                asm volatile("s_waitcnt lgkmcnt(0)" ::: "memory");
                {
                    int lane_e = lane; asm volatile("" : "+v"(lane_e));
                    const int c16 = lane_e & 15, qs = lane_e >> 4;
                    const f32x4 og0 = *(const f32x4*)(a.out_norm_b_g + h * 128 + 8 * c16) * Y8_SB, og1 = *(const f32x4*)(a.out_norm_b_g + h * 128 + 8 * c16 + 4) * Y8_SB;
#pragma unroll
                    for (int hf = 0; hf < 2; ++hf) {
                    h8 gbv[4], ovv[4];
#pragma unroll
                    for (int i = 0; i < 4; ++i) {
                        const int q = qs + 4 * (4 * hf + i); const size_t tk = (size_t)b * SEQ + t_e + q;
                        gbv[i] = __builtin_nontemporal_load((const h8*)(GBm + tk * 2048 + h * 128 + 8 * c16));
                        ovv[i] = *(const LAS h8*)(ot + q * 128 + 8 * c16);
                    }
#pragma unroll
                    for (int i = 0; i < 4; ++i) {
                        const int q = qs + 4 * (4 * hf + i); const size_t tk = (size_t)b * SEQ + t_e + q;
                        u32x2 w;
                        w.x = pk_fp8x4((float)ovv[i][0] * og0[0] * (float)gbv[i][0], (float)ovv[i][1] * og0[1] * (float)gbv[i][1], (float)ovv[i][2] * og0[2] * (float)gbv[i][2], (float)ovv[i][3] * og0[3] * (float)gbv[i][3]);
                        w.y = pk_fp8x4((float)ovv[i][4] * og1[0] * (float)gbv[i][4], (float)ovv[i][5] * og1[1] * (float)gbv[i][5], (float)ovv[i][6] * og1[2] * (float)gbv[i][6], (float)ovv[i][7] * og1[3] * (float)gbv[i][7]);
                        *(u32x2*)(Y + tk * DM + 2048 + h * 128 + 8 * c16) = w;
                    }
                    asm volatile("" ::: "memory");
                    }
                }
#undef ATT_DMA
#undef ATT_PK4
            }
        }
    }
    SEAM(4);

    if (IN(5)) {
        pg8::Gemm g{Y, WTout, NT, DM, DM}; pg8::StaticOrder S; S.init(NT, DM, G, blk);
        EpiOut E{a.x, a.out, MOD, SSQA, SSQB};
        pg8::gemm_phase<EpiOut, true, true, true>(lds, g, S, E);
    }
#undef IN
#undef SEAM
}

extern "C" void kernel_launch(void* const* d_in, const int* in_sizes, int n_in, void* d_out, int out_size, void* d_ws, size_t ws_size, hipStream_t stream) {
    static int grid = 0;
    if (grid == 0) {
        if (n_in != 16 || out_size != NT * DM || ws_size < WS_END) { fprintf(stderr, "kernel_launch: unexpected shapes (n_in %d out %d ws %zu)\n", n_in, out_size, ws_size); grid = -1; return; }
        int dev = 0, cus = 0, per_cu = 0;
        hipGetDevice(&dev);
        hipDeviceGetAttribute(&cus, hipDeviceAttributeMultiprocessorCount, dev);
        hipFuncSetAttribute((const void*)fwd_kernel, hipFuncAttributeMaxDynamicSharedMemorySize, LDS_BYTES);
        hipOccupancyMaxActiveBlocksPerMultiprocessor(&per_cu, (const void*)fwd_kernel, 512, LDS_BYTES);
        if (per_cu < 1) { fprintf(stderr, "kernel_launch: occupancy query says %d blocks per CU\n", per_cu); grid = -1; return; }
        grid = cus;
        if (grid > 256) grid = 256;
        (void)hipGetLastError();
    }
    if (grid < 0) return;
    Args a{};
    a.x = (const float*)d_in[0]; a.c = (const float*)d_in[1]; a.w_ada = (const float*)d_in[2]; a.b_ada = (const float*)d_in[3]; a.norm_g = (const float*)d_in[4];
    a.w_in = (const float*)d_in[5]; a.ln_v_g = (const float*)d_in[6]; a.ln_v_b = (const float*)d_in[7]; a.w_s = (const float*)d_in[8]; a.b_s = (const float*)d_in[9];
    a.q_norm_g = (const float*)d_in[10]; a.k_norm_g = (const float*)d_in[11]; a.rel_bias = (const float*)d_in[12]; a.out_norm_a_g = (const float*)d_in[13];
    a.out_norm_b_g = (const float*)d_in[14]; a.w_out = (const float*)d_in[15];
    a.out = (float*)d_out; a.ws = (unsigned char*)d_ws; a.ph_lo = 0; a.ph_hi = 6;
    (void)hipMemsetAsync(d_ws, 0, XCD_BAR_WORDS * 4 + 256, stream);
    void* args[] = {&a};
    hipError_t e = hipLaunchCooperativeKernel((const void*)fwd_kernel, dim3(grid), dim3(512), args, LDS_BYTES, stream);
    if (e != hipSuccess) fprintf(stderr, "kernel_launch: cooperative launch failed: %s (grid %d)\n", hipGetErrorString(e), grid);
}
```

Baseline: 1.468 ms.

## Run part of input projection in FP8, use DPP/permlane reductions, rework top-k bisection

Splits the combined input-projection GEMM so the first 21 column blocks (the gMLP u/v/gate region) run as an FP8 GEMM. This needs an FP8 copy of the normalised activations and an FP8 transposed weight slice, and the epilogue rescales the results. Wave reductions switch from shfl_xor to DPP and permlane swap instructions, and the top-k threshold search changes from bitwise radix to value-space bisection, with mask words gathered via writelane. It also retunes gMLP unit distribution, reorders indexer LDS loads around the epilogue, and drops nontemporal loads. FP8 quantisation of the input projection risks accuracy loss in exchange for higher matrix throughput.

```diff
diff --git a/kernel.hip b/kernel.hip
--- a/kernel.hip
+++ b/kernel.hip
@@ -24,6 +24,7 @@
 constexpr size_t MiB = 1u << 20;
 constexpr size_t WS_WTIN = 1 * MiB;
 constexpr size_t WS_WTOUT = 123 * MiB;
+constexpr size_t WS_W8IN = 547 * MiB;
 constexpr size_t WS_H = 155 * MiB;
 constexpr size_t WS_U = 219 * MiB;
 constexpr size_t WS_V = 251 * MiB;
@@ -40,26 +41,31 @@
 constexpr size_t WS_VSTAT = 468 * MiB;
 constexpr size_t WS_MASK = 470 * MiB;
 constexpr size_t WS_Y = 472 * MiB;
+constexpr size_t WS_H8 = 504 * MiB;
 constexpr size_t WS_SSQA = 536 * MiB;
 constexpr size_t WS_SSQB = 537 * MiB;
 constexpr size_t WS_KN = 538 * MiB;
 constexpr size_t WS_WS16 = 546 * MiB;
-constexpr size_t WS_END = 547 * MiB;
+constexpr size_t WS_END = 571 * MiB;
 
 constexpr int LDS_BYTES = 147456;
 constexpr int LDS_X = 131072;
 
-__device__ __forceinline__ float wave_sum(float v) {
-#pragma unroll
-    for (int o = 1; o < 64; o <<= 1) v += __shfl_xor(v, o);
-    return v;
-}
+template <int CTRL> __device__ __forceinline__ float dpp_mov(float x) { return __int_as_float(__builtin_amdgcn_update_dpp(0, __float_as_int(x), CTRL, 0xF, 0xF, false)); }
+__device__ __forceinline__ float sum4(float x) { x += dpp_mov<0xB1>(x); x += dpp_mov<0x4E>(x); return x; }
+__device__ __forceinline__ float sum16(float x) { x = sum4(x); x += dpp_mov<0x141>(x); x += dpp_mov<0x140>(x); return x; }
+__device__ __forceinline__ float xsum16(float x) { const auto r = __builtin_amdgcn_permlane16_swap(__float_as_uint(x), __float_as_uint(x), false, false); return __uint_as_float(r[0]) + __uint_as_float(r[1]); }
+__device__ __forceinline__ float xsum32(float x) { const auto r = __builtin_amdgcn_permlane32_swap(__float_as_uint(x), __float_as_uint(x), false, false); return __uint_as_float(r[0]) + __uint_as_float(r[1]); }
+__device__ __forceinline__ float sum32(float x) { return xsum16(sum16(x)); }
+__device__ __forceinline__ float wave_sum(float v) { return xsum32(sum32(v)); }
 __device__ __forceinline__ float wave_max(float v) {
 #pragma unroll
     for (int o = 1; o < 64; o <<= 1) v = fmaxf(v, __shfl_xor(v, o));
     return v;
 }
-constexpr float Y8_SA = 8.f, Y8_SB = 32.f, W8_S = 256.f;
+constexpr float Y8_SA = 8.f, Y8_SB = 32.f, W8_S = 256.f, H8_S = 16.f;
+constexpr int F8LO = 0, F8HI = 21, F8N = F8HI - F8LO;
+constexpr int GM_UPI = 6;
 __device__ __forceinline__ float clamp448(float v) { return __builtin_amdgcn_fmed3f(v, -448.f, 448.f); }
 __device__ __forceinline__ unsigned pk_fp8x4(float a, float b, float c, float d) {
     int r = __builtin_amdgcn_cvt_pk_fp8_f32(clamp448(a), clamp448(b), 0, false); r = __builtin_amdgcn_cvt_pk_fp8_f32(clamp448(c), clamp448(d), r, true); return (unsigned)r; }
@@ -83,19 +89,20 @@
 struct Unit { int pm, pn; };
 struct Gemm { const void* A; const void* Bt; int M, N, K; };
 struct StaticOrder {
-    int nM, nN, nwg, G, c;
-    __host__ __device__ void init(int M, int N, int G_, int c_) { nM = M / BM; nN = N / BM; nwg = nM * nN; G = G_; c = c_; }
+    int nM, nN, nwg, G, c, gap_at, gap;
+    __host__ __device__ void init(int M, int N, int G_, int c_, int gap_at_ = 0, int gap_ = 0) { nM = M / BM; nN = N / BM; nwg = nM * nN; G = G_; c = c_; gap_at = gap_at_; gap = gap_; }
     __host__ __device__ bool next(int i, Unit& u) const {
         const long L = (long)i * G + c; if (L >= nwg) return false;
         int wgid = (int)L; { const int q = nwg / NXCD, r = nwg % NXCD, xcd = wgid % NXCD, off = wgid / NXCD; wgid = (xcd < r ? xcd * (q + 1) : r * (q + 1) + (xcd - r) * q) + off; }
         const int nig = WGM * nN, gid = wgid / nig, fm = gid * WGM, gsz = (nM - fm) < WGM ? (nM - fm) : WGM;
-        u.pm = fm + ((wgid % nig) % gsz); u.pn = (wgid % nig) / gsz; return true;
+        u.pm = fm + ((wgid % nig) % gsz); u.pn = (wgid % nig) / gsz; if (u.pn >= gap_at) u.pn += gap; return true;
     }
 };
 
 template <class Epi, bool ALIGN_EPI = true, bool SP2 = true, bool FP8 = false>
 __device__ __forceinline__ void gemm_phase(LAS unsigned char* lds, const Gemm g, const StaticOrder& S, const Epi& E) {
-    const int tid = threadIdx.x, wid = __builtin_amdgcn_readfirstlane(tid >> 6), lane = tid & 63, wr = wid >> 2, wc = wid & 3, fr = lane & 15, fq = lane >> 4;
+    int tid_ = threadIdx.x; asm volatile("" : "+v"(tid_));
+    const int tid = tid_, wid = __builtin_amdgcn_readfirstlane(tid >> 6), lane = tid & 63, wr = wid >> 2, wc = wid & 3, fr = lane & 15, fq = lane >> 4;
     const int K = g.K, RB = FP8 ? K : 2 * K  , nt = RB / 128;
     unsigned voffA[2], voffB[2];
 #pragma unroll
@@ -157,7 +164,7 @@
             const char* a1 = cA + (size_t)(t + 1) * kstep;
             const char* a2 = last ? nA : cA + (size_t)(t + 2) * kstep; const char* b2 = last ? nB : cB + (size_t)(t + 2) * kstep;
             const char* a3 = a2 + kstep; const char* b3 = b2 + kstep;
-            if constexpr (Epi::HAS_MID) { if (t == nt / 2) E.mid(acc, ui, wr, fr, lds); }
+            if constexpr (Epi::HAS_MID) { if (t == nt / 2) { int le_ = threadIdx.x & 15; asm volatile("" : "+v"(le_)); E.mid(acc, ui, wr, le_, lds); } }
             if constexpr (SP2) {
             PG8_LDB(B0, 0, 0); PG8_LDB(B1, 0, 1); PG8_SCHED; PG8_LDA(At, 0, 0); PG8_STAGE(PG8_SA(1, 1), a1 + hstep, voffA);
             PG8_WAIT_V(8); PG8_WAIT_L(0); PG8_BAR; PG8_MMA(0, 0, At, B0); PG8_MMA(0, 1, At, B1); PG8_BAR; PG8_SCHED;
@@ -187,7 +194,8 @@
                     }
         }
         if constexpr (ALIGN_EPI) { if (wr == 0) PG8_BAR; }
-        E(acc, cur, ui, wr, wc, fr, fq, lds);
+        { int le_ = threadIdx.x & 63; asm volatile("" : "+v"(le_));
+          E(acc, cur, ui, wr, wc, le_ & 15, le_ >> 4, lds); }
         if constexpr (Epi::HAS_AFTER) E.after_unit(ui);
         if (!has_next) break;
 #pragma unroll
@@ -221,10 +229,11 @@
 struct EpiZ {
     static constexpr bool PERM = true, HAS_MID = false, HAS_AFTER = true;
     unsigned char* ws; float* WI; f32x2* VSTAT; unsigned* done5;
+    float zs; int trig;
     __device__ __forceinline__ void begin(const pg8::Unit&, int, LAS unsigned char*) const {}
     __device__ __forceinline__ void mid(f32x4 (&)[2][2][4][2], int, int, int, LAS unsigned char*) const {}
     __device__ __forceinline__ void after_unit(int ui) const {
-        if (ui == 5) {
+        if (ui == trig) {
             asm volatile("s_waitcnt vmcnt(0)" ::: "memory");
             __syncthreads();
             if (threadIdx.x == 0) {
@@ -235,6 +244,7 @@
         }
     }
     __device__ __forceinline__ void operator()(const f32x4 (&acc)[2][2][4][2], const pg8::Unit& u, int, int wr, int wc, int fr, int fq, LAS unsigned char*) const {
+        asm volatile("" : "+v"(fr), "+v"(fq));
         const int pn = u.pn;
         const int kind = pn < 16 ? 1 : ((pn < 24 || (pn >= 36 && pn < 44)) ? 2 : 0);
         const bool stats = (pn >= 8 && pn < 16);
@@ -261,7 +271,7 @@
                 for (int bj = 0; bj < 2; ++bj) {
                     float v[8];
 #pragma unroll
-                    for (int j = 0; j < 4; ++j) { v[j] = acc[ai][bj][m][0][j]; v[4 + j] = acc[ai][bj][m][1][j]; }
+                    for (int j = 0; j < 4; ++j) { v[j] = acc[ai][bj][m][0][j] * zs; v[4 + j] = acc[ai][bj][m][1][j] * zs; }
                     if (kind == 1) {
 #pragma unroll
                         for (int j = 0; j < 8; ++j) v[j] = gelu_tanh(v[j]);
@@ -290,8 +300,7 @@
                     }
                 }
                 if (stats) {
-                    s1 += __shfl_xor(s1, 16); s1 += __shfl_xor(s1, 32);
-                    s2 += __shfl_xor(s2, 16); s2 += __shfl_xor(s2, 32);
+                    s1 = xsum32(xsum16(s1)); s2 = xsum32(xsum16(s2));
                     if (fq == 0) VSTAT[(size_t)row * 32 + (pn - 8) * 4 + wc] = (f32x2){s1, s2};
                 }
             }
@@ -302,7 +311,7 @@
     static constexpr bool PERM = false, HAS_MID = true, HAS_AFTER = false;
     const float* x; float* out; const float* mod; const float* ssqa; const float* ssqb;
     __device__ __forceinline__ void begin(const pg8::Unit& u, int ui, LAS unsigned char* lds) const {
-        const int tid = threadIdx.x;
+        int tid = threadIdx.x; asm volatile("" : "+v"(tid));
         if (tid < 256) {
             const int row = u.pm * 256 + tid;
             const f32x4* pa = (const f32x4*)(ssqa + (size_t)row * 16);
@@ -460,13 +469,15 @@
     __syncthreads();
 }
 
+__device__ __forceinline__ unsigned tk_key(unsigned bits) { return (bits & 0x80000000u) ? ~bits : (bits | 0x80000000u); }
+__device__ __forceinline__ float tk_val(unsigned k) { return __uint_as_float((k & 0x80000000u) ? (k & 0x7FFFFFFFu) : ~k); }
 __device__ __forceinline__ void topk_select(unsigned (&uk)[32], int t, unsigned* mrow, int lane, LAS unsigned* cb) {
+    unsigned wlo = 0u, whi = 0u;
+#define TK_PUT(i_, m_) do { asm volatile("s_nop 4\n\tv_writelane_b32 %0, %2, %4\n\tv_writelane_b32 %1, %3, %4" : "+v"(wlo), "+v"(whi) : "s"((unsigned)(m_)), "s"((unsigned)((m_) >> 32)), "n"(i_)); } while (0)
     if (t + 1 <= TOPK) {
-#pragma unroll 4
-        for (int i = 0; i < 32; ++i) {
-            const unsigned long long m = __ballot(64 * i + lane <= t);
-            if (lane == 0) *(u32x2*)(mrow + 2 * i) = (u32x2){(unsigned)m, (unsigned)(m >> 32)};
-        }
+#pragma unroll
+        for (int i = 0; i < 32; ++i) { const unsigned long long m = __ballot(64 * i + lane <= t); TK_PUT(i, m); }
+        if (lane < 32) *(u32x2*)(mrow + 2 * lane) = (u32x2){wlo, whi};
         return;
     }
 #define TK_COUNT(cand_, cnt_) do { int c0_ = 0, c1_ = 0; \
@@ -475,34 +486,33 @@
         c_ += __builtin_amdgcn_update_dpp(0, c_, 0xB1, 0xF, 0xF, false); c_ += __builtin_amdgcn_update_dpp(0, c_, 0x4E, 0xF, 0xF, false); \
         c_ += __builtin_amdgcn_update_dpp(0, c_, 0x141, 0xF, 0xF, false); c_ += __builtin_amdgcn_update_dpp(0, c_, 0x140, 0xF, 0xF, false); \
         cnt_ = __builtin_amdgcn_readlane(c_, 0) + __builtin_amdgcn_readlane(c_, 16) + __builtin_amdgcn_readlane(c_, 32) + __builtin_amdgcn_readlane(c_, 48); } while (0)
-    unsigned M = 0u;
-#pragma unroll
-    for (int i = 0; i < 32; ++i) M = uk[i] > M ? uk[i] : M;
-#pragma unroll
-    for (int o = 1; o < 64; o <<= 1) { const unsigned v = (unsigned)__shfl_xor((int)M, o); M = v > M ? v : M; }
-    M = (unsigned)__builtin_amdgcn_readfirstlane((int)M);
-    unsigned T = 0u; bool exact = false; int bit = 31;
-    int cnt_lo = 1 << 30, cnt_hi = 0;
+    unsigned M = 0u, mn = 0xFFFFFFFFu;
+#pragma unroll
+    for (int i = 0; i < 32; ++i) { M = uk[i] > M ? uk[i] : M; const unsigned k1 = uk[i] - 1u; mn = k1 < mn ? k1 : mn; }
+#pragma unroll
+    for (int o = 1; o < 64; o <<= 1) { const unsigned v = (unsigned)__shfl_xor((int)M, o); M = v > M ? v : M; const unsigned w = (unsigned)__shfl_xor((int)mn, o); mn = w < mn ? w : mn; }
+    M = (unsigned)__builtin_amdgcn_readfirstlane((int)M); mn = (unsigned)__builtin_amdgcn_readfirstlane((int)mn);
+    unsigned lok = mn + 1u, hik = M + 1u;
+    float lof = tk_val(lok), hif = tk_val(M);
+    int cnt_lo = t + 1, cnt_hi = 0; bool exact = false;
 #pragma unroll 1
-    for (int nb = 8; nb >= 5; --nb) {
-        const unsigned P = M & ~((1u << (32 - nb)) - 1u);
-        int cnt; TK_COUNT(P, cnt);
-        if (cnt >= TOPK) { T = P; bit = 31 - nb; cnt_lo = cnt; exact = (cnt == TOPK); break; }
-    }
-#pragma unroll 1
-    for (; bit >= 0 && !exact && cnt_lo - cnt_hi > 64; --bit) {
-        const unsigned cand = T | (1u << bit);
-        int cnt; TK_COUNT(cand, cnt);
-        if (cnt >= TOPK) { T = cand; cnt_lo = cnt; } else cnt_hi = cnt;
+    while (!exact && cnt_lo - cnt_hi > 64 && hik - lok > 1u) {
+        float cf = 0.5f * lof + 0.5f * hif;
+        unsigned ck = tk_key(__float_as_uint(cf));
+        if (!(ck > lok && ck < hik)) { ck = lok + ((hik - lok) >> 1); cf = tk_val(ck); }
+        ck = (unsigned)__builtin_amdgcn_readfirstlane((int)ck);
+        int cnt; TK_COUNT(ck, cnt);
+        if (cnt >= TOPK) { lok = ck; lof = cf; cnt_lo = cnt; } else { hik = ck; hif = cf; cnt_hi = cnt; }
         if (cnt == TOPK) exact = true;
     }
 #undef TK_COUNT
-    if (!exact && bit >= 0) {
-        const unsigned top = T >> (bit + 1);
+    unsigned T = lok;
+    if (!exact && cnt_lo - cnt_hi <= 64) {
+        const unsigned span = hik - lok;
         int base = 0;
 #pragma unroll
         for (int i = 0; i < 32; ++i) {
-            const bool al = (uk[i] >> (bit + 1)) == top;
+            const bool al = (uk[i] - lok) < span;
             const unsigned long long m = __ballot(al);
             if (m) {
                 if (al) cb[base + (int)__builtin_amdgcn_mbcnt_hi((unsigned)(m >> 32), __builtin_amdgcn_mbcnt_lo((unsigned)m, 0u))] = uk[i];
@@ -512,20 +522,19 @@
         asm volatile("s_waitcnt lgkmcnt(0)" ::: "memory");
         const unsigned key = (lane < base) ? cb[lane] : 0u;
         const int r = TOPK - cnt_hi;
+        unsigned lo2 = lok, hi2 = hik;
 #pragma unroll 1
-        for (int b = bit; b >= 0; --b) {
-            const unsigned cand = T | (1u << b);
-            if (__popcll(__ballot(key >= cand)) >= r) T = cand;
-        }
+        while (hi2 - lo2 > 1u) {
+            const unsigned mid = lo2 + ((hi2 - lo2) >> 1);
+            if (__popcll(__ballot(key >= mid)) >= r) lo2 = mid; else hi2 = mid;
+        }
+        T = lo2;
         exact = (cnt_hi + __popcll(__ballot(key >= T)) == TOPK);
     }
     asm volatile("" : "+v"(T));
     if (exact) {
 #pragma unroll
-        for (int i = 0; i < 32; ++i) {
-            const unsigned long long m = __ballot(uk[i] >= T);
-            if (lane == 0) *(u32x2*)(mrow + 2 * i) = (u32x2){(unsigned)m, (unsigned)(m >> 32)};
-        }
+        for (int i = 0; i < 32; ++i) { const unsigned long long m = __ballot(uk[i] >= T); TK_PUT(i, m); }
     } else {
         int cgt = 0;
 #pragma unroll
@@ -542,9 +551,11 @@
             while (ce > need) { eq &= ~(1ull << (63 - __clzll(eq))); --ce; }
             need -= ce;
             const unsigned long long m = gt | eq;
-            if (lane == 0) *(u32x2*)(mrow + 2 * i) = (u32x2){(unsigned)m, (unsigned)(m >> 32)};
-        }
-    }
+            wlo = (lane == i) ? (unsigned)m : wlo; whi = (lane == i) ? (unsigned)(m >> 32) : whi;
+        }
+    }
+    if (lane < 32) *(u32x2*)(mrow + 2 * lane) = (u32x2){wlo, whi};
+#undef TK_PUT
 }
 
 struct GmlpPar { const float* ln_v_g; const float* ln_v_b; const float* b_s; const float* out_norm_a_g; };
@@ -563,10 +574,10 @@
     { const f32x2* vp = VSTAT + (size_t)(tok0 + stt) * 32 + spart * 8;
 #pragma unroll
       for (int q = 0; q < 8; ++q) stv[q] = vp[q]; }
-    const int vcc = (tid & 15) * 8;
+    const int vcc = ((tid >> 4) & 15) * 8, vtk = (tid >> 8) * 16 + (tid & 15);
     h8 gvv[4];
 #pragma unroll
-    for (int p = 0; p < 4; ++p) gvv[p] = __builtin_nontemporal_load((const h8*)(VBl + tile + ((p * 512 + tid) >> 4) * 128 + vcc));
+    for (int p = 0; p < 4; ++p) gvv[p] = *(const h8*)(VBl + tile + (vtk + 32 * p) * 128 + vcc);
     const f32x4 lg0 = *(const f32x4*)(a.ln_v_g + c0 + vcc), lg1 = *(const f32x4*)(a.ln_v_g + c0 + vcc + 4);
     const f32x4 lb0 = *(const f32x4*)(a.ln_v_b + c0 + vcc), lb1 = *(const f32x4*)(a.ln_v_b + c0 + vcc + 4);
     h8 wfr[8];
@@ -582,14 +593,14 @@
         float s1 = 0.f, s2 = 0.f;
 #pragma unroll
         for (int q = 0; q < 8; ++q) { s1 += stv[q].x; s2 += stv[q].y; }
-        s1 += __shfl_xor(s1, 1); s1 += __shfl_xor(s1, 2); s2 += __shfl_xor(s2, 1); s2 += __shfl_xor(s2, 2);
+        s1 = sum4(s1); s2 = sum4(s2);
         const float mean = s1 * (1.0f / 2048.0f), var = fmaxf(s2 * (1.0f / 2048.0f) - mean * mean, 0.f);
         if (spart == 0) { mu[stt] = mean; mu[128 + stt] = 1.0f / sqrtf(var + EPS); }
     }
     __syncthreads();
 #pragma unroll
     for (int p = 0; p < 4; ++p) {
-        const int s_ = (p * 512 + tid) >> 4;
+        const int s_ = vtk + 32 * p;
         const float m_ = mu[s_], r_ = mu[128 + s_];
 #pragma unroll
         for (int q = 0; q < 4; ++q) {
@@ -625,8 +636,7 @@
         f32x4 y; float ss = 0.f;
 #pragma unroll
         for (int q = 0; q < 4; ++q) { y[q] = (float)gu[i][q] * (spv[q] + bsv[i]); ss += y[q] * y[q]; y[q] = y[q] * og[q] * (float)gg[i][q]; }
-#pragma unroll
-        for (int o = 1; o < 32; o <<= 1) ss += __shfl_xor(ss, o);
+        ss = sum32(ss);
         if (cq == 0) SSQA[row * 16 + hh] = ss;
         *(unsigned*)(Y + row * DM + c0 + 4 * cq) = pk_fp8x4(y[0] * Y8_SA, y[1] * Y8_SA, y[2] * Y8_SA, y[3] * Y8_SA);
     }
@@ -685,7 +695,7 @@
     f32x2* VSTAT = (f32x2*)(ws + WS_VSTAT); unsigned* MASK = (unsigned*)(ws + WS_MASK);
     float* SSQA = (float*)(ws + WS_SSQA); float* SSQB = (float*)(ws + WS_SSQB);
     const int lo = a.ph_lo, hi = a.ph_hi;
-    const int gmlp_pre = (G == 256) ? 768 : 0;
+    const int gmlp_pre = (G == 256) ? 96 * GM_UPI : 0;
 #ifndef PHMASK
 #define PHMASK 63
 #endif
@@ -720,7 +730,9 @@
 #pragma unroll
                 for (int b = 0; b < NB; ++b) *(f32x2*)(MODP + ((size_t)ks * NB + b) * (3 * DM) + j0) = acc[b];
             } else if (it < N_ADA + N_TIN) {
-                const int r = it - N_ADA; p0_transpose_item(a.w_in, DM, NZ, WTin, scr, r / (NZP / 32), r % (NZP / 32), lane);
+                const int r = it - N_ADA, kb_ = r / (NZP / 32), nb_ = r % (NZP / 32);
+                if (nb_ >= F8LO * 8 && nb_ < F8HI * 8) p0_transpose_item_f8(a.w_in + F8LO * 256, DM, NZ, ws + WS_W8IN, scr, kb_, nb_ - F8LO * 8, lane);
+                else p0_transpose_item(a.w_in, DM, NZ, WTin, scr, kb_, nb_, lane);
             } else if (it < N_ADA + N_TIN + N_TOUT) {
                 const int r = it - N_ADA - N_TIN; p0_transpose_item_f8(a.w_out, DM, DM, WTout, scr, r / (DM / 32), r % (DM / 32), lane);
             } else {
@@ -766,13 +778,14 @@
 #pragma unroll
             for (int j = 0; j < 16; ++j) { v[j] = __builtin_nontemporal_load(xr + 64 * j); ss += (v[j].x * v[j].x + v[j].y * v[j].y) + (v[j].z * v[j].z + v[j].w * v[j].w); }
             const float rstd = 1.0f / sqrtf(wave_sum(ss) * (1.0f / DM) + EPS);
-            u32x2* o8 = (u32x2*)(H + (size_t)row * DM) + lane;
+            u32x2* o8 = (u32x2*)(H + (size_t)row * DM) + lane; unsigned* o4 = (unsigned*)(ws + WS_H8 + (size_t)row * DM) + lane;
 #pragma unroll
             for (int j = 0; j < 16; ++j) {
                 const int col = 256 * j + 4 * lane;
                 const f32x4 sf = *(const LAS f32x4*)(sh + col), sc = *(const LAS f32x4*)(sh + DM + col);
                 const f32x4 hv = v[j] * rstd * sc + sf;
                 u32x2 w; w.x = pk_h2(hv.x, hv.y); w.y = pk_h2(hv.z, hv.w); o8[64 * j] = w;
+                o4[64 * j] = pk_fp8x4(hv.x * H8_S, hv.y * H8_S, hv.z * H8_S, hv.w * H8_S);
                 if ((j & 3) == 3) asm volatile("" ::: "memory");
             }
         }
@@ -780,11 +793,17 @@
     SEAM(1);
 
     if (IN(2)) {
-        pg8::Gemm g{H, WTin, NT, NZP, DM}; pg8::StaticOrder S; S.init(NT, NZP, G, blk);
         unsigned* done5 = (unsigned*)ws + XCD_BAR_WORDS;
-        EpiZ E{ws, WI, VSTAT, done5};
+        {
+            pg8::Gemm g8{ws + WS_H8, ws + WS_W8IN - (size_t)F8LO * 256 * DM, NT, F8N * 256, DM}; pg8::StaticOrder S8; S8.init(NT, F8N * 256, G, blk, 0, F8LO);
+            EpiZ E8{ws, WI, VSTAT, done5, 1.0f / (H8_S * W8_S), (F8N >= 24) ? (F8N * 32 / 256 - 1) : -1};
+            pg8::gemm_phase<EpiZ, true, true, true>(lds, g8, S8, E8);
+        }
+        __syncthreads();
+        pg8::Gemm g{H, WTin, NT, NZP - F8N * 256, DM}; pg8::StaticOrder S; S.init(NT, NZP - F8N * 256, G, blk, F8LO, F8N);
+        EpiZ E{ws, WI, VSTAT, done5, 1.0f, (24 - F8N + 3) / 4 - 1};
         pg8::gemm_phase<EpiZ>(lds, g, S, E);
-        if (gmlp_pre > 0 && blk >= G - gmlp_pre / 8) {
+        if (gmlp_pre > 0 && blk >= 160) {
             if (tid == 0) {
                 unsigned sp_ = 0;
                 while (__hip_atomic_load(done5, __ATOMIC_RELAXED, __HIP_MEMORY_SCOPE_AGENT) < (unsigned)G) { __builtin_amdgcn_s_sleep(2); if (++sp_ > (1u << 22)) break; }
@@ -793,8 +812,9 @@
             }
             __syncthreads();
             const GmlpPar gp{a.ln_v_g, a.ln_v_b, a.b_s, a.out_norm_a_g};
-            const int u0 = (blk - (G - gmlp_pre / 8)) * 8;
-            for (int k = 0; k < 8; ++k) gmlp_unit(u0 + k, UBl, VBl, GABl, (const _Float16*)(ws + WS_WS16), VSTAT, Y, SSQA, gp, lds, tid, lane, wave);
+            const int u0 = (blk - 160) * GM_UPI;
+#pragma unroll 1
+            for (int k = 0; k < GM_UPI; ++k) gmlp_unit(u0 + k, UBl, VBl, GABl, (const _Float16*)(ws + WS_WS16), VSTAT, Y, SSQA, gp, lds, tid, lane, wave);
         }
     }
     SEAM(2);
@@ -813,7 +833,7 @@
                 float f[8], ss = 0.f;
 #pragma unroll
                 for (int j = 0; j < 8; ++j) { f[j] = (float)kv[i][j]; ss += f[j] * f[j]; }
-                ss += __shfl_xor(ss, 1); ss += __shfl_xor(ss, 2); ss += __shfl_xor(ss, 4); ss += __shfl_xor(ss, 8);
+                ss = sum16(ss);
                 const float rk = 1.0f / sqrtf(ss * (1.0f / 128.0f) + EPS);
                 u32x4 w; w.x = pk_h2(f[0] * rk, f[1] * rk); w.y = pk_h2(f[2] * rk, f[3] * rk); w.z = pk_h2(f[4] * rk, f[5] * rk); w.w = pk_h2(f[6] * rk, f[7] * rk);
                 if (tok < NT) *(u32x4*)(KNw + (size_t)tok * 512 + 8 * lane_k) = w;
@@ -823,7 +843,7 @@
                 float f[8], ss = 0.f;
 #pragma unroll
                 for (int j = 0; j < 8; ++j) { f[j] = (float)k8[j]; ss += f[j] * f[j]; }
-                ss += __shfl_xor(ss, 1); ss += __shfl_xor(ss, 2); ss += __shfl_xor(ss, 4); ss += __shfl_xor(ss, 8);
+                ss = sum16(ss);
                 const float rk = 1.0f / sqrtf(ss * (1.0f / 128.0f) + EPS);
                 u32x4 w; w.x = pk_h2(f[0] * rk, f[1] * rk); w.y = pk_h2(f[2] * rk, f[3] * rk); w.z = pk_h2(f[4] * rk, f[5] * rk); w.w = pk_h2(f[6] * rk, f[7] * rk);
                 *(u32x4*)(KNw + (size_t)tok * 512 + 8 * lane_k) = w;
@@ -847,7 +867,7 @@
                     int r32_p = r32, hi_p = hi; asm volatile("" : "+v"(r32_p), "+v"(hi_p));
                     const _Float16* qp = QIm + tokA * 4096 + r32_p * 128 + 8 * hi_p;
 #pragma unroll
-                    for (int kk = 0; kk < 8; ++kk) { qaA[kk] = __builtin_nontemporal_load((const h8*)(qp + 16 * kk)); qaB[kk] = __builtin_nontemporal_load((const h8*)(qp + 4096 + 16 * kk)); }
+                    for (int kk = 0; kk < 8; ++kk) { qaA[kk] = *(const h8*)(qp + 16 * kk); qaB[kk] = *(const h8*)(qp + 4096 + 16 * kk); }
                     const float* wp = WI + tokA * 32 + 4 * hi_p;
 #pragma unroll
                     for (int r = 0; r < 16; ++r) { wA[r] = wp[(r & 3) + 8 * (r >> 2)]; wB[r] = wp[32 + (r & 3) + 8 * (r >> 2)]; }
@@ -868,9 +888,9 @@
                         sa = __builtin_fmaf(wA[r], relu1(aA0[r]), sa); sb = __builtin_fmaf(wB[r], relu1(aB0[r]), sb); \
                         sc1 = __builtin_fmaf(wA[r], relu1(aA1[r]), sc1); sd = __builtin_fmaf(wB[r], relu1(aB1[r]), sd); } \
                       \
-                    const float mineA = (lane < 32) ? sa : sc1, othA = (lane < 32) ? sc1 : sa; \
-                    const float mineB = (lane < 32) ? sb : sd, othB = (lane < 32) ? sd : sb; \
-                    const float totA = mineA + __shfl_xor(othA, 32), totB = mineB + __shfl_xor(othB, 32); \
+                    const auto swA_ = __builtin_amdgcn_permlane32_swap(__float_as_uint(sa), __float_as_uint(sc1), false, false);     \
+                    const auto swB_ = __builtin_amdgcn_permlane32_swap(__float_as_uint(sb), __float_as_uint(sd), false, false); \
+                    const float totA = __uint_as_float(swA_[0]) + __uint_as_float(swA_[1]), totB = __uint_as_float(swB_[0]) + __uint_as_float(swB_[1]); \
                     scw[64 * (cc_) + lane] = totA; \
                     _Pragma("unroll") for (int i = 0; i < 32; ++i) scB[i] = (i == (cc_)) ? totB : scB[i]; \
                 } while (0)
@@ -881,13 +901,17 @@
                     __builtin_amdgcn_s_barrier();
                     asm volatile("" ::: "memory");
                     if (c + 3 < ngr) IDX_DMA(c + 3);
-                    if (grpY && cpend >= 0) { IDX_EPI(cpend); cpend = -1; }
-                    if (64 * c <= tB) {
+                    {
                         const LAS unsigned char* rb = ring + (c & 3) * 16384;
                         const LAS unsigned char* rp0 = rb + r32 * 256;
                         h8 f0[8], f1[8];
 #pragma unroll
-                        for (int kk = 0; kk < 8; ++kk) { f0[kk] = *(const LAS h8*)(rp0 + (((2 * kk + hi) ^ (r32 & 15)) << 4)); f1[kk] = *(const LAS h8*)(rp0 + 8192 + (((2 * kk + hi) ^ (r32 & 15)) << 4)); }
+                        for (int kk = 0; kk < 4; ++kk) f0[kk] = *(const LAS h8*)(rp0 + (((2 * kk + hi) ^ (r32 & 15)) << 4));
+                        if (grpY && cpend >= 0) { IDX_EPI(cpend); cpend = -1; }
+#pragma unroll
+                        for (int kk = 4; kk < 8; ++kk) f0[kk] = *(const LAS h8*)(rp0 + (((2 * kk + hi) ^ (r32 & 15)) << 4));
+#pragma unroll
+                        for (int kk = 0; kk < 8; ++kk) f1[kk] = *(const LAS h8*)(rp0 + 8192 + (((2 * kk + hi) ^ (r32 & 15)) << 4));
 #pragma unroll
                         for (int r = 0; r < 16; ++r) { aA0[r] = 0.f; aB0[r] = 0.f; aA1[r] = 0.f; aB1[r] = 0.f; }
                         __builtin_amdgcn_s_setprio(1);
@@ -992,10 +1016,10 @@
                     const _Float16* qp = QBm + ((size_t)b * SEQ + t_p) * 2048 + h * 128 + 8 * hi_p;
                     float ss = 0.f;
 #pragma unroll
-                    for (int d0 = 0; d0 < 8; ++d0) { qr[d0] = __builtin_nontemporal_load((const h8*)(qp + 16 * d0));
+                    for (int d0 = 0; d0 < 8; ++d0) { qr[d0] = *(const h8*)(qp + 16 * d0);
 #pragma unroll
                         for (int j = 0; j < 8; ++j) { const float f = (float)qr[d0][j]; ss += f * f; } }
-                    ss += __shfl_xor(ss, 32);
+                    ss = xsum32(ss);
                     const float rs = 1.0f / sqrtf(ss * (1.0f / 128.0f) + EPS);
 #pragma unroll
                     for (int d0 = 0; d0 < 8; ++d0) {
@@ -1052,7 +1076,7 @@
                 }
 #undef ATT_TILE
                 int t_e = 64 * qb + 32 * qh, r32_e = r32, hi_e = hi; asm volatile("" : "+v"(t_e), "+v"(r32_e), "+v"(hi_e));
-                lsum += __shfl_xor(lsum, 32);
+                lsum = xsum32(lsum);
                 if (hi_e == 0) li_l[r32_e] = lsum;
                 asm volatile("s_waitcnt lgkmcnt(0)" ::: "memory");
                 LAS _Float16* ot = (LAS _Float16*)(lds + L_V) + wave * 4096;
@@ -1063,8 +1087,7 @@
                     float ssq = 0.f;
 #pragma unroll
                     for (int d0 = 0; d0 < 4; ++d0) { const float ov = o[d0][r] * rl; ssq += ov * ov; ot[qrow * 128 + 32 * d0 + r32_e] = (_Float16)ov; }
-#pragma unroll
-                    for (int of = 1; of < 32; of <<= 1) ssq += __shfl_xor(ssq, of);
+                    ssq = sum32(ssq);
                     if (r32_e == 0) SSQB[((size_t)b * SEQ + t_e + qrow) * 16 + h] = ssq;
                 }
                 asm volatile("s_waitcnt lgkmcnt(0)" ::: "memory");
```

Measured after the change: 1.300 ms. 1.13x faster.
